# Kernel optimization log

Measured on AMD Instinct MI355X. Metric: run time of the kernel, lower is better.

Reference implementation:

```python
"""One inference step of a hybrid decoder layer: a DSA-style indexed sparse attention branch and a
stick-breaking attention branch run in parallel on the same RMS-normalised input. Each branch is
projected to D_MODEL, the two are merged by per-channel sigmoid gates, and one output projection
follows. A SwiGLU FFN and a final RMSNorm complete the layer.

Inputs
  x_prompt    (BATCH, SEQ, D_MODEL)          new sequences, positions 0..SEQ-1
  x_sample    (DEC_BATCH, DEC_SEQ, D_MODEL)  new tokens at positions PAST_LEN..PAST_LEN+DEC_SEQ-1
  cache_kv_a  (DEPTH, N_POOL, PAGE_SIZE, 2, N_KV_A, HEAD_DIM)     paged [rotary key, value] rows, mixer A
  cache_k_idx (DEPTH, N_POOL, PAGE_SIZE, IDX_DIM)                 paged rotary indexer keys, mixer A
  cache_kv_b  (DEPTH, N_POOL, PAGE_SIZE, 2, N_HEADS_B, HEAD_DIM)  paged [key, value] rows, mixer B
  page_table  (DEC_BATCH, N_PAGES) int32, logical page -> physical page
  weights (leading DEPTH axis) and the final norm gain.

Returns
  (y_prompt, y_sample, new_kv_a_prompt, new_k_idx_prompt, new_kv_b_prompt,
   new_kv_a_sample, new_k_idx_sample, new_kv_b_sample)
  y_prompt           (BATCH, SEQ, D_MODEL)
  y_sample           (DEC_BATCH, DEC_SEQ, D_MODEL)
  new_kv_a_prompt    (DEPTH, BATCH, SEQ, 2, N_KV_A, HEAD_DIM)
  new_k_idx_prompt   (DEPTH, BATCH, SEQ, IDX_DIM)
  new_kv_b_prompt    (DEPTH, BATCH, SEQ, 2, N_HEADS_B, HEAD_DIM)
  new_kv_a_sample    (DEPTH, DEC_BATCH, DEC_SEQ, 2, N_KV_A, HEAD_DIM)
  new_k_idx_sample   (DEPTH, DEC_BATCH, DEC_SEQ, IDX_DIM)
  new_kv_b_sample    (DEPTH, DEC_BATCH, DEC_SEQ, 2, N_HEADS_B, HEAD_DIM)
  These are per-token rows in the trailing layout of the paged caches.
"""
import jax, jax.numpy as jnp
from jax import lax

D_MODEL = 1024
BATCH = 4
SEQ = 4096
DEPTH = 1
DEC_BATCH = 32
DEC_SEQ = 4
PAST_LEN = 8192
PAGE_SIZE = 128

HEAD_DIM = 64
N_HEADS_A = 8
N_KV_A = 2
GROUP_A = N_HEADS_A // N_KV_A
N_IDX_HEADS = 8
IDX_DIM = 64
TOPK_MAX = 256
N_HEADS_B = 8
Q_A_W = N_HEADS_A * HEAD_DIM
KV_A_W = 2 * N_KV_A * HEAD_DIM
Q_I_W = N_IDX_HEADS * IDX_DIM
Q_B_W = N_HEADS_B * HEAD_DIM
KV_B_W = 2 * N_HEADS_B * HEAD_DIM
IN_W = Q_A_W + KV_A_W + Q_I_W + IDX_DIM + N_IDX_HEADS + Q_B_W + KV_B_W + 2 * D_MODEL
D_FF = -(-8 * D_MODEL // (3 * 256)) * 256
ROPE_THETA = 10000.0
QBLK = 128
RMS_EPS = 1e-6


def _rmsnorm(x, g):
    x32 = x.astype(jnp.float32)
    y = x32 * lax.rsqrt(jnp.mean(x32 * x32, axis=-1, keepdims=True) + RMS_EPS)
    return (y * g.astype(jnp.float32)).astype(x.dtype)


def _rope(x, pos):
    half = x.shape[-1] // 2
    inv_freq = ROPE_THETA ** (-jnp.arange(half, dtype=jnp.float32) / half)
    ang = pos.astype(jnp.float32)[:, None] * inv_freq[None, :]
    cos = jnp.cos(ang)[:, None, :]
    sin = jnp.sin(ang)[:, None, :]
    x1 = x[..., :half].astype(jnp.float32)
    x2 = x[..., half:].astype(jnp.float32)
    return jnp.concatenate([x1 * cos - x2 * sin, x2 * cos + x1 * sin], axis=-1).astype(x.dtype)


def _project(xn, w_in, pos):
    b, t, _ = xn.shape
    y = xn @ w_in
    sizes = (Q_A_W, KV_A_W, Q_I_W, IDX_DIM, N_IDX_HEADS, Q_B_W, KV_B_W)
    offs = []
    acc = 0
    for s in sizes:
        acc += s
        offs.append(acc)
    p = jnp.split(y, offs, axis=-1)
    q_a = _rope(p[0].reshape(b, t, N_HEADS_A, HEAD_DIM), pos)
    kv = p[1].reshape(b, t, 2, N_KV_A, HEAD_DIM)
    kv_a = jnp.stack([_rope(kv[:, :, 0], pos), kv[:, :, 1]], axis=2)
    q_i = _rope(p[2].reshape(b, t, N_IDX_HEADS, IDX_DIM), pos)
    k_i = _rope(p[3].reshape(b, t, 1, IDX_DIM), pos)[:, :, 0]
    w_i = p[4] * (N_IDX_HEADS ** -0.5)
    q_b = p[5].reshape(b, t, N_HEADS_B, HEAD_DIM)
    kv_b = p[6].reshape(b, t, 2, N_HEADS_B, HEAD_DIM)
    gates = jax.nn.sigmoid(p[7].astype(jnp.float32)).astype(xn.dtype).reshape(b, t, 2, D_MODEL)
    return q_a, kv_a, q_i, k_i, w_i, q_b, kv_b, gates


def _dsa_block(qpos, q_a, q_i, w_i, kv_a, k_i):
    b, tb = q_a.shape[:2]
    n_keys = k_i.shape[1]
    n_sel = max(1, min(TOPK_MAX, n_keys // 4))
    rel = jax.nn.relu(jnp.einsum('bthe,bse->bths', q_i, k_i).astype(jnp.float32))
    score = jnp.einsum('bth,bths->bts', w_i.astype(jnp.float32), rel) * (IDX_DIM ** -0.5)
    kpos = jnp.arange(n_keys, dtype=jnp.int32)
    causal = kpos[None, :] <= qpos[:, None]
    score = jnp.where(causal[None], score, -jnp.inf)
    _, idx = lax.top_k(score, n_sel)
    valid = idx <= qpos[None, :, None]
    sel = jax.vmap(lambda rows, ii: rows[ii])(kv_a, idx)
    qg = q_a.reshape(b, tb, N_KV_A, GROUP_A, HEAD_DIM)
    s = jnp.einsum('btcgd,btncd->btcgn', qg, sel[:, :, :, 0]).astype(jnp.float32) * (HEAD_DIM ** -0.5)
    s = jnp.where(valid[:, :, None, None, :], s, -jnp.inf)
    p = jax.nn.softmax(s, axis=-1).astype(q_a.dtype)
    o = jnp.einsum('btcgn,btncd->btcgd', p, sel[:, :, :, 1])
    return o.reshape(b, tb, Q_A_W)


def _sb_block(qpos, q_b, kv_b):
    b, tb = q_b.shape[:2]
    n_keys = kv_b.shape[1]
    z = jnp.einsum('bthd,bshd->bhts', q_b, kv_b[:, :, 0]).astype(jnp.float32) * (HEAD_DIM ** -0.5)
    kpos = jnp.arange(n_keys, dtype=jnp.int32)
    strict = (kpos[None, :] < qpos[:, None])[None, None]
    log_beta = jax.nn.log_sigmoid(z)
    log_rest = jnp.where(strict, log_beta - z, 0.0)
    later = lax.cumsum(log_rest, axis=3, reverse=True) - log_rest
    a = jnp.where(strict, jnp.exp(log_beta + later), 0.0)
    o = jnp.einsum('bhts,bshd->bthd', a.astype(q_b.dtype), kv_b[:, :, 1])
    return o.reshape(b, tb, Q_B_W)


def _sweep(fn, pos, *qs):
    t = pos.shape[0]
    if t % QBLK != 0 or t <= QBLK:
        return fn(pos, *qs)
    nb = t // QBLK

    def split(a):
        return jnp.moveaxis(a.reshape(a.shape[0], nb, QBLK, *a.shape[2:]), 1, 0)

    out = lax.map(lambda args: fn(*args), (pos.reshape(nb, QBLK),) + tuple(split(a) for a in qs))
    out = jnp.moveaxis(out, 0, 1)
    return out.reshape(out.shape[0], t, *out.shape[3:])


def _mixers(pos, q_a, kv_a_ctx, q_i, k_i_ctx, w_i, q_b, kv_b_ctx, gates, w_br_a, w_br_b, w_o):
    o_a = _sweep(lambda qp, qa, qi, wi: _dsa_block(qp, qa, qi, wi, kv_a_ctx, k_i_ctx), pos, q_a, q_i, w_i)
    o_b = _sweep(lambda qp, qb: _sb_block(qp, qb, kv_b_ctx), pos, q_b)
    merged = gates[:, :, 0] * (o_a @ w_br_a) + gates[:, :, 1] * (o_b @ w_br_b)
    return merged @ w_o


def _ffn(h, w_gate, w_up, w_down):
    return (jax.nn.silu(h @ w_gate) * (h @ w_up)) @ w_down


def _gather_pages(pool, page_table):
    rows = pool[page_table]
    b, n_pages, page = rows.shape[:3]
    return rows.reshape(b, n_pages * page, *rows.shape[3:])


def setup_inputs(seed: int = 0) -> dict:
    key = jax.random.key(seed)
    ks = jax.random.split(key, 20)
    f32 = jnp.float32
    n_pages = PAST_LEN // PAGE_SIZE
    n_used = DEC_BATCH * n_pages
    n_pool = n_used + max(1, n_used // 4)

    def nrm(k, shape, scale=1.0):
        return jax.random.normal(k, shape, f32) * scale

    page_table = jax.random.permutation(ks[5], n_pool)[:n_used].reshape(DEC_BATCH, n_pages).astype(jnp.int32)
    return {
        'x_prompt': nrm(ks[0], (BATCH, SEQ, D_MODEL)),
        'x_sample': nrm(ks[1], (DEC_BATCH, DEC_SEQ, D_MODEL)),
        'cache_kv_a': nrm(ks[2], (DEPTH, n_pool, PAGE_SIZE, 2, N_KV_A, HEAD_DIM)),
        'cache_k_idx': nrm(ks[3], (DEPTH, n_pool, PAGE_SIZE, IDX_DIM)),
        'cache_kv_b': nrm(ks[4], (DEPTH, n_pool, PAGE_SIZE, 2, N_HEADS_B, HEAD_DIM)),
        'page_table': page_table,
        'w_in': nrm(ks[6], (DEPTH, D_MODEL, IN_W), D_MODEL ** -0.5),
        'w_br_a': nrm(ks[7], (DEPTH, Q_A_W, D_MODEL), Q_A_W ** -0.5),
        'w_br_b': nrm(ks[8], (DEPTH, Q_B_W, D_MODEL), Q_B_W ** -0.5),
        'w_o': nrm(ks[9], (DEPTH, D_MODEL, D_MODEL), D_MODEL ** -0.5),
        'norm_attn': 1.0 + nrm(ks[10], (DEPTH, D_MODEL), 0.01),
        'norm_ffn': 1.0 + nrm(ks[11], (DEPTH, D_MODEL), 0.01),
        'w_ffn_gate': nrm(ks[12], (DEPTH, D_MODEL, D_FF), D_MODEL ** -0.5),
        'w_ffn_up': nrm(ks[13], (DEPTH, D_MODEL, D_FF), D_MODEL ** -0.5),
        'w_ffn_down': nrm(ks[14], (DEPTH, D_FF, D_MODEL), D_FF ** -0.5),
        'norm_final': 1.0 + nrm(ks[15], (D_MODEL,), 0.01),
    }


def reference(x_prompt, x_sample, cache_kv_a, cache_k_idx, cache_kv_b, page_table, w_in, w_br_a, w_br_b,
              w_o, norm_attn, norm_ffn, w_ffn_gate, w_ffn_up, w_ffn_down, norm_final):
    pos_p = jnp.arange(x_prompt.shape[1], dtype=jnp.int32)
    past_len = page_table.shape[1] * cache_kv_a.shape[2]
    pos_s = past_len + jnp.arange(x_sample.shape[1], dtype=jnp.int32)
    hp, hs = x_prompt, x_sample
    kv_a_p, k_i_p, kv_b_p, kv_a_s, k_i_s, kv_b_s = [], [], [], [], [], []
    for layer in range(DEPTH):
        xn = _rmsnorm(hp, norm_attn[layer])
        q_a, kv_a, q_i, k_i, w_i, q_b, kv_b, gates = _project(xn, w_in[layer], pos_p)
        hp = hp + _mixers(pos_p, q_a, kv_a, q_i, k_i, w_i, q_b, kv_b, gates,
                          w_br_a[layer], w_br_b[layer], w_o[layer])
        hp = hp + _ffn(_rmsnorm(hp, norm_ffn[layer]), w_ffn_gate[layer], w_ffn_up[layer], w_ffn_down[layer])
        kv_a_p.append(kv_a)
        k_i_p.append(k_i)
        kv_b_p.append(kv_b)

        xn = _rmsnorm(hs, norm_attn[layer])
        q_a, kv_a, q_i, k_i, w_i, q_b, kv_b, gates = _project(xn, w_in[layer], pos_s)
        kv_a_ctx = jnp.concatenate([_gather_pages(cache_kv_a[layer], page_table), kv_a], axis=1)
        k_i_ctx = jnp.concatenate([_gather_pages(cache_k_idx[layer], page_table), k_i], axis=1)
        kv_b_ctx = jnp.concatenate([_gather_pages(cache_kv_b[layer], page_table), kv_b], axis=1)
        hs = hs + _mixers(pos_s, q_a, kv_a_ctx, q_i, k_i_ctx, w_i, q_b, kv_b_ctx, gates,
                          w_br_a[layer], w_br_b[layer], w_o[layer])
        hs = hs + _ffn(_rmsnorm(hs, norm_ffn[layer]), w_ffn_gate[layer], w_ffn_up[layer], w_ffn_down[layer])
        kv_a_s.append(kv_a)
        k_i_s.append(k_i)
        kv_b_s.append(kv_b)
    y_prompt = _rmsnorm(hp, norm_final)
    y_sample = _rmsnorm(hs, norm_final)
    return (y_prompt, y_sample, jnp.stack(kv_a_p), jnp.stack(k_i_p), jnp.stack(kv_b_p),
            jnp.stack(kv_a_s), jnp.stack(k_i_s), jnp.stack(kv_b_s))
```

## Files before the change

kernel.hip:

```cpp
#include <hip/hip_runtime.h>
#include <cstdio>
#include <cstdint>

#define LAS __attribute__((address_space(3)))
#define GAS __attribute__((address_space(1)))
typedef _Float16 f16;
typedef _Float16 half8 __attribute__((ext_vector_type(8)));
typedef _Float16 half4 __attribute__((ext_vector_type(4)));
typedef _Float16 half2v __attribute__((ext_vector_type(2)));
typedef float f32x2 __attribute__((ext_vector_type(2)));
typedef float f32x4 __attribute__((ext_vector_type(4)));
typedef float f32x16 __attribute__((ext_vector_type(16)));
typedef unsigned u32x4 __attribute__((ext_vector_type(4)));
typedef unsigned u32x2 __attribute__((ext_vector_type(2)));
typedef short s16x4 __attribute__((ext_vector_type(4)));

namespace pg8 {
constexpr int BM = 256, BK = 64, HALF = 128, HTB = HALF * BK * 2  , STAGE_BYTES = 8 * HTB, NXCD = 8, WGM = 8;

__host__ __device__ __forceinline__ int lds_byte(int r, int c) { const int st = (r >> 4) * 2 + (c >> 5), rr = r & 15, cc = c & 31, ob = rr * 64 + cc * 2; return st * 1024 + (ob ^ (((ob >> 9) & 1) << 5)); }
__host__ __device__ __forceinline__ void stage_rc(int b, int& R, int& C) { const int st = b / 1024, sb = b % 1024, swz = sb ^ (((sb >> 9) & 1) << 5); R = (st >> 1) * 16 + swz / 64; C = (st & 1) * 32 + (swz % 64) / 2; }
__host__ __device__ __forceinline__ int perm32(int rho) { const int n = rho >> 4, i = rho & 15; return 8 * (i >> 2) + 4 * n + (i & 3); }

struct Unit { int pm, pn, ka, kb, sub; };
struct Gemm { const f16* A; const f16* Bt; int lda, ldb, K; };

struct StaticOrder {
    int nM, nN, nwg, G, c;
    __host__ __device__ void init(int M, int N, int G_, int c_) { nM = M / BM; nN = N / BM; nwg = nM * nN; G = G_; c = c_; }
    __host__ __device__ bool next(int i, Unit& u) const {
        const long L = (long)i * G + c; if (L >= nwg) return false;
        int wgid = (int)L; { const int q = nwg / NXCD, r = nwg % NXCD, xcd = wgid % NXCD, off = wgid / NXCD; wgid = (xcd < r ? xcd * (q + 1) : r * (q + 1) + (xcd - r) * q) + off; }
        const int nig = WGM * nN, gid = wgid / nig, fm = gid * WGM, gsz = (nM - fm) < WGM ? (nM - fm) : WGM;
        u.pm = fm + ((wgid % nig) % gsz); u.pn = (wgid % nig) / gsz; u.ka = 0; u.kb = 0; u.sub = 1; return true;
    }
};
struct PairOrder {
    StaticOrder S; int K;
    __host__ __device__ bool next(int i, Unit& u) const { if (!S.next(i >> 1, u)) return false; u.sub = i & 1; u.ka = u.kb = (i & 1) * K; return true; }
};

template <class Epi, class Sched, bool ALIGN_EPI = false>
__device__ __forceinline__ void gemm_phase(LAS unsigned char* lds, const Gemm g, const Sched& S, const Epi& E) {
    const int tid = threadIdx.x, wid = __builtin_amdgcn_readfirstlane(tid >> 6), lane = tid & 63, wr = wid >> 2, wc = wid & 3, fr = lane & 15, fq = lane >> 4;
    const int nt = g.K / BK;
    unsigned voffA[2], voffB[2];
#pragma unroll
    for (int i = 0; i < 2; ++i) { int R, C; stage_rc(tid * 16 + i * 8192, R, C); const int Rb = (R & ~31) + perm32(R & 31);
        voffA[i] = (unsigned)(R * g.lda + C) * 2u; voffB[i] = (unsigned)(Rb * g.ldb + C) * 2u; }
    const size_t kstep = (size_t)(BK * 2);
    const size_t hstepA = (size_t)HALF * g.lda * 2, hstepB = (size_t)HALF * g.ldb * 2;
    const size_t tstepA = 2 * hstepA, tstepB = 2 * hstepB;
    const unsigned ldsw = (unsigned)wid * 1024u;
    const int aoff = lds_byte(wr * 64 + fr, fq * 8), boff = lds_byte(wc * 32 + fr, fq * 8);
#define PG8_SA(b, h) (((b) * 2 + (h)) * HTB)
#define PG8_SB(b, h) ((4 + (b) * 2 + (h)) * HTB)
#define PG8_STAGE(bufoff, gbase, voff) do { _Pragma("unroll") for (int _i = 0; _i < 2; ++_i) \
        __builtin_amdgcn_global_load_lds((const unsigned*)((const char*)(gbase) + (voff)[_i]), (LAS unsigned*)(lds + (bufoff) + ldsw + _i * 8192), 16, 0, 0); } while (0)
#define PG8_LDA(dst, b, h) do { _Pragma("unroll") for (int m = 0; m < 4; ++m) _Pragma("unroll") for (int k = 0; k < 2; ++k) dst[m][k] = *(const LAS half8*)(lds + PG8_SA(b, h) + aoff + m * 2048 + k * 1024); } while (0)
#define PG8_LDB(dst, b, h) do { _Pragma("unroll") for (int n = 0; n < 2; ++n) _Pragma("unroll") for (int k = 0; k < 2; ++k) dst[n][k] = *(const LAS half8*)(lds + PG8_SB(b, h) + boff + n * 2048 + k * 1024); } while (0)
#define PG8_MMA(ai, bj, At, Bt) do { __builtin_amdgcn_s_setprio(1); _Pragma("unroll") for (int m = 0; m < 4; ++m) _Pragma("unroll") for (int n = 0; n < 2; ++n) _Pragma("unroll") for (int k = 0; k < 2; ++k) \
        acc[ai][bj][m][n] = __builtin_amdgcn_mfma_f32_16x16x32_f16(Bt[n][k], At[m][k], acc[ai][bj][m][n], 0, 0, 0); __builtin_amdgcn_s_setprio(0); } while (0)
#define PG8_WAIT_V(n) asm volatile("s_waitcnt vmcnt(" #n ")" ::: "memory")
#define PG8_WAIT_L(n) asm volatile("s_waitcnt lgkmcnt(" #n ")" ::: "memory")
#define PG8_BAR __builtin_amdgcn_s_barrier()
#define PG8_SCHED __builtin_amdgcn_sched_barrier(0)
#define PG8_ZERO() do { _Pragma("unroll") for (int a = 0; a < 2; ++a) _Pragma("unroll") for (int b = 0; b < 2; ++b) _Pragma("unroll") for (int m = 0; m < 4; ++m) _Pragma("unroll") for (int n = 0; n < 2; ++n) acc[a][b][m][n] = (f32x4){0.f, 0.f, 0.f, 0.f}; } while (0)
    Unit cur, nxt; int ui = 0;
    if (!S.next(0, cur)) return;
    f32x4 acc[2][2][4][2];
    PG8_ZERO();
    half8 At[4][2], B0[2][2], B1[2][2];
    const char* cA = (const char*)g.A + (size_t)cur.pm * tstepA + (size_t)cur.ka * 2; const char* cB = (const char*)g.Bt + (size_t)cur.pn * tstepB + (size_t)cur.kb * 2;
    PG8_STAGE(PG8_SB(0, 0), cB, voffB); PG8_STAGE(PG8_SB(0, 1), cB + hstepB, voffB); PG8_STAGE(PG8_SA(0, 0), cA, voffA); PG8_STAGE(PG8_SA(0, 1), cA + hstepA, voffA);
    if (wr == 1) PG8_BAR;
    PG8_WAIT_V(2); PG8_BAR;
    PG8_STAGE(PG8_SB(1, 0), cB + kstep, voffB); PG8_STAGE(PG8_SA(1, 0), cA + kstep, voffA); PG8_STAGE(PG8_SB(1, 1), cB + hstepB + kstep, voffB);
    PG8_WAIT_V(6); PG8_BAR;
    for (;;) {
        const bool has_next = S.next(ui + 1, nxt);
        const char* nA = has_next ? (const char*)g.A + (size_t)nxt.pm * tstepA + (size_t)nxt.ka * 2 : cA; const char* nB = has_next ? (const char*)g.Bt + (size_t)nxt.pn * tstepB + (size_t)nxt.kb * 2 : cB;
        for (int t = 0; t < nt; t += 2) {
            const bool last = (t == nt - 2);
            const char* a1 = cA + (size_t)(t + 1) * kstep;
            const char* a2 = last ? nA : cA + (size_t)(t + 2) * kstep; const char* b2 = last ? nB : cB + (size_t)(t + 2) * kstep;
            const char* a3 = a2 + kstep; const char* b3 = b2 + kstep;
            PG8_LDB(B0, 0, 0); PG8_LDB(B1, 0, 1); PG8_SCHED; PG8_LDA(At, 0, 0); PG8_STAGE(PG8_SA(1, 1), a1 + hstepA, voffA);
            PG8_WAIT_V(8); PG8_WAIT_L(0); PG8_BAR; PG8_MMA(0, 0, At, B0); PG8_MMA(0, 1, At, B1); PG8_BAR; PG8_SCHED;
            PG8_LDA(At, 0, 1); PG8_STAGE(PG8_SB(0, 0), b2, voffB); PG8_STAGE(PG8_SB(0, 1), b2 + hstepB, voffB); PG8_STAGE(PG8_SA(0, 0), a2, voffA);
            PG8_WAIT_V(8); PG8_WAIT_L(0); PG8_BAR; PG8_MMA(1, 0, At, B0); PG8_MMA(1, 1, At, B1); PG8_BAR; PG8_SCHED;
            PG8_LDB(B0, 1, 0); PG8_LDB(B1, 1, 1); PG8_SCHED; PG8_LDA(At, 1, 0); PG8_STAGE(PG8_SA(0, 1), a2 + hstepA, voffA);
            PG8_WAIT_V(8); PG8_WAIT_L(0); PG8_BAR; PG8_MMA(0, 0, At, B0); PG8_MMA(0, 1, At, B1); PG8_BAR; PG8_SCHED;
            PG8_LDA(At, 1, 1); PG8_STAGE(PG8_SB(1, 0), b3, voffB); PG8_STAGE(PG8_SB(1, 1), b3 + hstepB, voffB); PG8_STAGE(PG8_SA(1, 0), a3, voffA);
            PG8_WAIT_V(8); PG8_WAIT_L(0); PG8_BAR; PG8_MMA(1, 0, At, B0); PG8_MMA(1, 1, At, B1); PG8_BAR; PG8_SCHED;
        }
        if constexpr (ALIGN_EPI) { if (wr == 0) PG8_BAR; }
        E(acc, cur, wr, wc, fr, fq);
        if (!has_next) break;
        if (E.zero_after(cur)) PG8_ZERO();
        cur = nxt; cA = nA; cB = nB; ++ui;
        if constexpr (ALIGN_EPI) { if (wr == 1) PG8_BAR; }
    }
    PG8_WAIT_V(0);
    if constexpr (!ALIGN_EPI) { if (wr == 0) PG8_BAR; }
    PG8_BAR;
#undef PG8_SA
#undef PG8_SB
#undef PG8_STAGE
#undef PG8_LDA
#undef PG8_LDB
#undef PG8_MMA
#undef PG8_WAIT_V
#undef PG8_WAIT_L
#undef PG8_BAR
#undef PG8_SCHED
#undef PG8_ZERO
}
}
#define MK_N_LAUNCHES 1

constexpr int DM = 1024, NB = 4, SEQ = 4096, DECB = 32, DECS = 4, PAST = 8192, PAGE = 128, NPAGES = PAST / PAGE;
constexpr int MP = NB * SEQ, MS = DECB * DECS, MR = MP + MS, MT = 16640;
constexpr int HD = 64, IN_W = 4936, NIN = 5120, DFF = 2816, NGU = 2 * DFF, TOPK = 256;
constexpr int NKS = PAST + DECS;
constexpr float RMS_EPS = 1e-6f;
constexpr int NROPE = SEQ + DECS;
constexpr size_t O_Y_P = 0, O_Y_S = O_Y_P + (size_t)MP * DM, O_KVA_P = O_Y_S + (size_t)MS * DM, O_KI_P = O_KVA_P + (size_t)MP * 256, O_KVB_P = O_KI_P + (size_t)MP * 64,
                 O_KVA_S = O_KVB_P + (size_t)MP * 1024, O_KI_S = O_KVA_S + (size_t)MS * 256, O_KVB_S = O_KI_S + (size_t)MS * 64, O_END = O_KVB_S + (size_t)MS * 1024;
static_assert(O_END == 39100416, "d_out size");

constexpr size_t MiB = 1u << 20;
constexpr size_t al(size_t x) { return (x + MiB - 1) / MiB * MiB; }
constexpr size_t WS_CTL = 0, CTL_ZERO_BYTES = 1 * MiB;
constexpr size_t WS_WIN = 2 * MiB;
constexpr size_t WS_WBR = WS_WIN + al((size_t)NIN * DM * 2);
constexpr size_t WS_WO = WS_WBR + al((size_t)DM * DM * 2);
constexpr size_t WS_WGU = WS_WO + al((size_t)DM * DM * 2);
constexpr size_t WS_WDN = WS_WGU + al((size_t)NGU * DM * 2);
constexpr size_t WS_ROPE = WS_WDN + al((size_t)DM * DFF * 2);
constexpr size_t WS_RSTD1 = WS_ROPE + al((size_t)NROPE * 32 * 8);
constexpr size_t WS_SS2 = WS_RSTD1 + al((size_t)MT * 4);
constexpr size_t WS_SS3 = WS_SS2 + al((size_t)MT * 16 * 4);
constexpr size_t WS_XH = WS_SS3 + al((size_t)MT * 16 * 4);
constexpr size_t WS_QA = WS_XH + al((size_t)MT * DM * 2);
constexpr size_t WS_KA = WS_QA + al((size_t)MT * 512 * 2);
constexpr size_t WS_VA = WS_KA + al((size_t)MT * 128 * 2);
constexpr size_t WS_QI = WS_VA + al((size_t)MT * 128 * 2);
constexpr size_t WS_KI = WS_QI + al((size_t)MT * 512 * 2);
constexpr size_t WS_WI = WS_KI + al((size_t)MT * 64 * 2);
constexpr size_t WS_QB = WS_WI + al((size_t)MT * 8 * 4);
constexpr size_t WS_KB = WS_QB + al((size_t)MT * 512 * 2);
constexpr size_t WS_VB = WS_KB + al((size_t)MT * 512 * 2);
constexpr size_t WS_G = WS_VB + al((size_t)MT * 512 * 2);
constexpr size_t WS_OAB = WS_G + al((size_t)MT * 2048 * 2);
constexpr size_t WS_MG = WS_OAB + al((size_t)MT * DM * 2);
constexpr size_t WS_H = WS_MG + al((size_t)MT * DM * 2);
constexpr size_t WS_HH = WS_H + al((size_t)MT * DM * 4);
constexpr size_t WS_ACT = WS_HH + al((size_t)MT * DM * 2);
constexpr size_t WS_END = WS_ACT + al((size_t)MT * DFF * 2);
constexpr int CW_QUEUE = 64;
constexpr int CW_BAR = 4096;

constexpr int RING_BYTES = 131072;
constexpr int LDS_BYTES = 163840;
constexpr int MISC_OFF = LDS_BYTES - 256;
constexpr int NWAVES = 8;

#define RLX_AGENT __ATOMIC_RELAXED, __HIP_MEMORY_SCOPE_AGENT
#define LDS_WAIT() asm volatile("s_waitcnt lgkmcnt(0)" ::: "memory")
#define VM_WAIT() asm volatile("s_waitcnt vmcnt(0)" ::: "memory")

#define XB_TMO      128
#define XB_XCNT(j)  (256  + 64 * (j))
#define XB_XSUB(j)  (1280 + 64 * (j))
#define XB_XGEN(j)  (2304 + 64 * (j))
#define XB_TOP      3328
#define XB_TOPGEN   3392
#define XCD_BAR_WORDS 3456
#define XB_SPIN_CAP (1u << 18)

__device__ __forceinline__ unsigned xb_ld(unsigned* p)              { return __hip_atomic_load(p, __ATOMIC_RELAXED, __HIP_MEMORY_SCOPE_AGENT); }
__device__ __forceinline__ unsigned xb_add(unsigned* p, unsigned v) { return __hip_atomic_fetch_add(p, v, __ATOMIC_RELAXED, __HIP_MEMORY_SCOPE_AGENT); }
__device__ __forceinline__ unsigned xb_xcc_id() { return (unsigned)__builtin_amdgcn_s_getreg((3 << 11) | 20) & 0xFu; }
#define XB_SPIN(cond, bar) do { unsigned _sp = 0; while (cond) { __builtin_amdgcn_s_sleep(1); \
    if ((++_sp & 255u) == 0u) { if (xb_ld(&(bar)[XB_TMO])) break; if (_sp > XB_SPIN_CAP) { atomicAdd(&(bar)[XB_TMO], 1u); break; } } } } while (0)

struct XcdBarrier { unsigned* bar; unsigned x; volatile LAS unsigned* st; };

__device__ __forceinline__ XcdBarrier xcd_barrier_post(unsigned* bar, volatile LAS unsigned* st) {
    XcdBarrier b; b.bar = bar; b.x = xb_xcc_id(); b.st = st;
    if (threadIdx.x == 0) (void)xb_add(&bar[XB_XCNT(b.x)], 1u);
    return b;
}
__device__ __forceinline__ void xcd_barrier_complete(unsigned* bar, unsigned x, unsigned& nloc, unsigned& nx) {
    const unsigned G = gridDim.x * gridDim.y * gridDim.z;
    unsigned sum, cnt, mine, sp = 0u;
    for (;;) {
        sum = 0u; cnt = 0u; mine = 0u;
#pragma unroll
        for (unsigned j = 0; j < 16; ++j) { const unsigned c = xb_ld(&bar[XB_XCNT(j)]); sum += c; cnt += (c > 0u) ? 1u : 0u; mine = (j == x) ? c : mine; }
        if (sum == G) break;
        __builtin_amdgcn_s_sleep(1);
        if ((++sp & 255u) == 0u) { if (xb_ld(&bar[XB_TMO])) break; if (sp > XB_SPIN_CAP) { atomicAdd(&bar[XB_TMO], 1u); break; } }
    }
    nloc = mine > 0u ? mine : 1u; nx = cnt > 0u ? cnt : 1u;
}
__device__ __forceinline__ void xcd_barrier(const XcdBarrier& b) {
    asm volatile("s_waitcnt vmcnt(0)" ::: "memory");
    __syncthreads();
    if (threadIdx.x == 0) {
        unsigned* bar = b.bar;
        __builtin_amdgcn_s_waitcnt(0);
        unsigned nloc = b.st[0], nx = b.st[1];
        if (nloc == 0u) { xcd_barrier_complete(bar, b.x, nloc, nx); b.st[0] = nloc; b.st[1] = nx; }
        const unsigned old = xb_add(&bar[XB_XSUB(b.x)], 1u);
        const unsigned gen = old / nloc;
        if (old + 1u == (gen + 1u) * nloc) {
            __builtin_amdgcn_fence(__ATOMIC_RELEASE, "agent");
            asm volatile("s_waitcnt vmcnt(0)" ::: "memory");
            const unsigned og = xb_add(&bar[XB_TOP], 1u);
            const unsigned tg = og / nx;
            if (og + 1u == (tg + 1u) * nx) xb_add(&bar[XB_TOPGEN], 1u);
            else XB_SPIN(xb_ld(&bar[XB_TOPGEN]) == tg, bar);
            __builtin_amdgcn_fence(__ATOMIC_ACQUIRE, "agent");
            xb_add(&bar[XB_XGEN(b.x)], 1u);
            asm volatile("s_waitcnt vmcnt(0)" ::: "memory");
        } else {
            XB_SPIN(xb_ld(&bar[XB_XGEN(b.x)]) == gen, bar);
            __builtin_amdgcn_fence(__ATOMIC_ACQUIRE, "agent");
            asm volatile("s_waitcnt vmcnt(0)" ::: "memory");
        }
    }
    __syncthreads();
}

struct Params {
    const float *x_p, *x_s, *c_kva, *c_ki, *c_kvb; const int* pt;
    const float *w_in, *w_bra, *w_brb, *w_o, *g_attn, *g_ffn, *w_gate, *w_up, *w_down, *g_final;
    float* out; unsigned char* ws;
    int ph_lo, ph_hi;
};
struct Frame {
    LAS unsigned char* lds; volatile LAS unsigned* MISC; unsigned* ctl;
    int tid, lane, wave, G, bx;
};
__device__ __forceinline__ float wave_sum(float v) {
#pragma unroll
    for (int o = 1; o < 64; o <<= 1) v += __shfl_xor(v, o);
    return v;
}
__device__ __forceinline__ unsigned pkh(float lo, float hi) { half2v h = {(f16)lo, (f16)hi}; return __builtin_bit_cast(unsigned, h); }
__device__ __forceinline__ u32x4 pk8(const float* v) { u32x4 w; w.x = pkh(v[0], v[1]); w.y = pkh(v[2], v[3]); w.z = pkh(v[4], v[5]); w.w = pkh(v[6], v[7]); return w; }
__host__ __device__ __forceinline__ int in_col(int hs, int d) { return hs < 21 ? hs * 64 + d : (hs == 21 ? 1344 + d : 1352 + (hs - 22) * 64 + d); }

__device__ __forceinline__ void tr_item(const float* __restrict__ W, int ldw, int k0, int L0, int nvalid, const float* __restrict__ scale, f16* dst, int lddst, LAS float* scr, int lane) {
#pragma unroll 8
    for (int i = 0; i < 32; ++i) { const int kk = 2 * i + (lane >> 5), c = lane & 31; float v = 0.f;
        if (c < nvalid) { v = W[(size_t)(k0 + kk) * ldw + L0 + c]; if (scale) v *= scale[k0 + kk]; }
        scr[kk * 33 + c] = v; }
    LDS_WAIT(); asm volatile("" ::: "memory");
    const int c8 = lane & 7;
#pragma unroll
    for (int j = 0; j < 4; ++j) { const int n = (lane >> 3) + 8 * j; const LAS float* s = scr + (8 * c8) * 33 + n;
        u32x4 o; o.x = pkh(s[0 * 33], s[1 * 33]); o.y = pkh(s[2 * 33], s[3 * 33]); o.z = pkh(s[4 * 33], s[5 * 33]); o.w = pkh(s[6 * 33], s[7 * 33]);
        *(u32x4*)(dst + (size_t)n * lddst + 8 * c8) = o; }
    LDS_WAIT(); asm volatile("" ::: "memory");
}

__device__ __forceinline__ void p0_prologue(const Frame& F, const Params& P) {
    unsigned char* ws = P.ws;
    LAS float* scr = (LAS float*)(F.lds + F.wave * 16384);
    const int gw = F.bx * NWAVES + F.wave, NGW = F.G * NWAVES;
    constexpr int I_IN = 16 * (NIN / 32), I_BR = 8 * 32, I_O = 16 * 32, I_GU = 16 * (NGU / 32), I_DN = (DFF / 64) * 32;
    constexpr int NITEMS = I_IN + 2 * I_BR + I_O + I_GU + I_DN;
    for (int it = gw; it < NITEMS; it += NGW) {
        int r = it;
        if (r < I_IN) { const int nb = r % (NIN / 32), kb = r / (NIN / 32), n0 = 32 * nb, pn = n0 >> 8, bj = (n0 >> 7) & 1, wc = (n0 >> 5) & 3, hs = 4 * pn + wc;
            const int nvalid = hs == 21 ? (bj == 0 ? 8 : 0) : (hs < 78 ? 32 : 0);
            tr_item(P.w_in, IN_W, 64 * kb, in_col(hs < 78 ? hs : 0, 32 * bj), nvalid, P.g_attn, (f16*)(ws + WS_WIN) + (size_t)n0 * DM + 64 * kb, DM, scr, F.lane); continue; }
        r -= I_IN;
        if (r < I_BR) { const int nb = r % 32, kb = r / 32; tr_item(P.w_bra, DM, 64 * kb, 32 * nb, 32, nullptr, (f16*)(ws + WS_WBR) + (size_t)(32 * nb) * DM + 64 * kb, DM, scr, F.lane); continue; }
        r -= I_BR;
        if (r < I_BR) { const int nb = r % 32, kb = r / 32; tr_item(P.w_brb, DM, 64 * kb, 32 * nb, 32, nullptr, (f16*)(ws + WS_WBR) + (size_t)(32 * nb) * DM + 512 + 64 * kb, DM, scr, F.lane); continue; }
        r -= I_BR;
        if (r < I_O) { const int nb = r % 32, kb = r / 32; tr_item(P.w_o, DM, 64 * kb, 32 * nb, 32, nullptr, (f16*)(ws + WS_WO) + (size_t)(32 * nb) * DM + 64 * kb, DM, scr, F.lane); continue; }
        r -= I_O;
        if (r < I_GU) { const int nb = r % (NGU / 32), kb = r / (NGU / 32), n0 = 32 * nb, pn = n0 >> 8, bj = (n0 >> 7) & 1, j0 = n0 & 127;
            tr_item(bj ? P.w_up : P.w_gate, DFF, 64 * kb, 128 * pn + j0, 32, P.g_ffn, (f16*)(ws + WS_WGU) + (size_t)n0 * DM + 64 * kb, DM, scr, F.lane); continue; }
        r -= I_GU;
        { const int nb = r % 32, kb = r / 32; tr_item(P.w_down, DM, 64 * kb, 32 * nb, 32, nullptr, (f16*)(ws + WS_WDN) + (size_t)(32 * nb) * DFF + 64 * kb, DFF, scr, F.lane); }
    }
    float* rstd1 = (float*)(ws + WS_RSTD1);
    for (int m = gw; m < MT; m += NGW) {
        u32x2* o8 = (u32x2*)((f16*)(ws + WS_XH) + (size_t)m * DM) + F.lane;
        if (m < MR) {
            const float* xrow = m < MP ? P.x_p + (size_t)m * DM : P.x_s + (size_t)(m - MP) * DM;
            const f32x4* xr = (const f32x4*)xrow + F.lane;
            f32x4 v[4]; float s = 0.f;
#pragma unroll
            for (int j = 0; j < 4; ++j) { v[j] = xr[64 * j]; s += (v[j].x * v[j].x + v[j].y * v[j].y) + (v[j].z * v[j].z + v[j].w * v[j].w); }
            s = wave_sum(s);
            if (F.lane == 0) rstd1[m] = 1.0f / sqrtf(s * (1.0f / DM) + RMS_EPS);
#pragma unroll
            for (int j = 0; j < 4; ++j) o8[64 * j] = (u32x2){pkh(v[j].x, v[j].y), pkh(v[j].z, v[j].w)};
        } else {
            if (F.lane == 0) rstd1[m] = 0.f;
#pragma unroll
            for (int j = 0; j < 4; ++j) o8[64 * j] = (u32x2){0u, 0u};
        }
    }
    f32x2* rope = (f32x2*)(ws + WS_ROPE);
    for (int e = F.bx * (NWAVES * 64) + F.tid; e < NROPE * 32; e += F.G * NWAVES * 64) {
        const int p = e >> 5, i = e & 31, pos = p < SEQ ? p : PAST + (p - SEQ);
        const float inv = (float)exp2(-(double)i * (13.287712379549449 / 32.0));
        const float ang = (float)pos * inv;
        const double a = (double)ang, n = rint(a * 0.15915494309189535);
        double r = fma(-n, 6.283185307179586, a); r = fma(-n, 2.4492935982947064e-16, r);
        rope[e] = (f32x2){cosf((float)r), sinf((float)r)};
    }
}
__device__ __forceinline__ void ld8(const f32x4 (&a)[2], float* v) { v[0] = a[0][0]; v[1] = a[0][1]; v[2] = a[0][2]; v[3] = a[0][3]; v[4] = a[1][0]; v[5] = a[1][1]; v[6] = a[1][2]; v[7] = a[1][3]; }
__device__ __forceinline__ void st8f(float* p, const float* v) { *(f32x4*)p = (f32x4){v[0], v[1], v[2], v[3]}; *(f32x4*)(p + 4) = (f32x4){v[4], v[5], v[6], v[7]}; }
__device__ __forceinline__ void st8h(f16* p, const float* v) { *(u32x4*)p = pk8(v); }
__device__ __forceinline__ void ld8h(const f16* p, float* v) { const half8 h = *(const half8*)p;
#pragma unroll
    for (int i = 0; i < 8; ++i) v[i] = (float)h[i]; }
#define EPI_CALL_ROWS() _Pragma("unroll") for (int ai = 0; ai < 2; ++ai) _Pragma("unroll") for (int m = 0; m < 4; ++m) row_op(acc[ai][0][m], acc[ai][1][m], u.pm * 256 + ai * 128 + wr * 64 + m * 16 + fr, u, wc, fq)

struct EpiInProj {
    const float* rstd; const f32x2* rope; float* out; unsigned char* ws;
    __device__ __forceinline__ bool zero_after(const pg8::Unit&) const { return true; }
    __device__ __forceinline__ void row_op(f32x4 (&a0)[2], f32x4 (&a1)[2], int row, const pg8::Unit& u, int wc, int fq) const {
        const int hs = 4 * u.pn + wc, d0 = 8 * fq;
        if (hs >= 78 || row >= MR) return;
        bool do_rope = false; int func = 0  ;
        size_t o32p = 0, o32s = 0; int p32 = 0; bool has32 = false;
        f16* o16 = nullptr; int p16 = 0;
        if (hs < 8)        { do_rope = true; o16 = (f16*)(ws + WS_QA) + hs * 64; p16 = 512; }
        else if (hs < 10)  { do_rope = true; o16 = (f16*)(ws + WS_KA) + (hs - 8) * 64; p16 = 128; has32 = true; o32p = O_KVA_P + (hs - 8) * 64; o32s = O_KVA_S + (hs - 8) * 64; p32 = 256; }
        else if (hs < 12)  { o16 = (f16*)(ws + WS_VA) + (hs - 10) * 64; p16 = 128; has32 = true; o32p = O_KVA_P + 128 + (hs - 10) * 64; o32s = O_KVA_S + 128 + (hs - 10) * 64; p32 = 256; }
        else if (hs < 20)  { do_rope = true; o16 = (f16*)(ws + WS_QI) + (hs - 12) * 64; p16 = 512; }
        else if (hs == 20) { do_rope = true; o16 = (f16*)(ws + WS_KI); p16 = 64; has32 = true; o32p = O_KI_P; o32s = O_KI_S; p32 = 64; }
        else if (hs == 21) { func = 2; }
        else if (hs < 30)  { o16 = (f16*)(ws + WS_QB) + (hs - 22) * 64; p16 = 512; }
        else if (hs < 38)  { o16 = (f16*)(ws + WS_KB) + (hs - 30) * 64; p16 = 512; has32 = true; o32p = O_KVB_P + (hs - 30) * 64; o32s = O_KVB_S + (hs - 30) * 64; p32 = 1024; }
        else if (hs < 46)  { o16 = (f16*)(ws + WS_VB) + (hs - 38) * 64; p16 = 512; has32 = true; o32p = O_KVB_P + 512 + (hs - 38) * 64; o32s = O_KVB_S + 512 + (hs - 38) * 64; p32 = 1024; }
        else               { func = 1; o16 = (f16*)(ws + WS_G) + (hs - 46) * 64; p16 = 2048; }
        const float rs = rstd[row];
        float v1[8], v2[8]; ld8(a0, v1); ld8(a1, v2);
#pragma unroll
        for (int i = 0; i < 8; ++i) { v1[i] *= rs; v2[i] *= rs; }
        if (func == 2) { if (fq == 0) { float* w = (float*)(ws + WS_WI) + (size_t)row * 8;
#pragma unroll
            for (int i = 0; i < 8; ++i) v1[i] *= 0.35355339059327373f; st8f(w, v1); } return; }
        if (do_rope) {
            const int pidx = row < MP ? (row & (SEQ - 1)) : SEQ + ((row - MP) & (DECS - 1));
            const f32x4* rp = (const f32x4*)(rope + (size_t)pidx * 32 + d0);
#pragma unroll
            for (int j = 0; j < 4; ++j) { const f32x4 cs = rp[j];
                const float x0 = v1[2 * j], y0 = v2[2 * j], x1 = v1[2 * j + 1], y1 = v2[2 * j + 1];
                v1[2 * j] = x0 * cs[0] - y0 * cs[1]; v2[2 * j] = y0 * cs[0] + x0 * cs[1];
                v1[2 * j + 1] = x1 * cs[2] - y1 * cs[3]; v2[2 * j + 1] = y1 * cs[2] + x1 * cs[3]; }
        }
        if (func == 1) {
#pragma unroll
            for (int i = 0; i < 8; ++i) { v1[i] = fmaxf(1.0f / (1.0f + __expf(-v1[i])), 6.0e-8f); v2[i] = fmaxf(1.0f / (1.0f + __expf(-v2[i])), 6.0e-8f); }
        }
        if (has32) { float* o = out + (row < MP ? o32p + (size_t)row * p32 : o32s + (size_t)(row - MP) * p32) + d0; st8f(o, v1); st8f(o + 32, v2); }
        f16* oh = o16 + (size_t)row * p16 + d0; st8h(oh, v1); st8h(oh + 32, v2);
    }
    __device__ __forceinline__ void operator()(f32x4 (&acc)[2][2][4][2], const pg8::Unit& u, int wr, int wc, int fr, int fq) const { EPI_CALL_ROWS(); }
};

struct EpiBranch {
    const f16* G; f16* MG;
    __device__ __forceinline__ bool zero_after(const pg8::Unit& u) const { return u.sub != 0; }
    __device__ __forceinline__ void row_op(f32x4 (&a0)[2], f32x4 (&a1)[2], int row, const pg8::Unit& u, int wc, int fq) const {
        if (row >= MR) return;
#pragma unroll
        for (int bj = 0; bj < 2; ++bj) { const int col = u.pn * 256 + bj * 128 + wc * 32 + 8 * fq; f32x4 (&a)[2] = bj ? a1 : a0;
            float g1[8]; ld8h(G + (size_t)row * 2048 + 1024 + col, g1);
            if (u.sub == 0) { float g0[8]; ld8h(G + (size_t)row * 2048 + col, g0);
#pragma unroll
                for (int i = 0; i < 8; ++i) a[i >> 2][i & 3] *= g0[i] / g1[i];
            } else { float v[8]; ld8(a, v);
#pragma unroll
                for (int i = 0; i < 8; ++i) v[i] *= g1[i];
                st8h(MG + (size_t)row * DM + col, v); }
        }
    }
    __device__ __forceinline__ void operator()(f32x4 (&acc)[2][2][4][2], const pg8::Unit& u, int wr, int wc, int fr, int fq) const { EPI_CALL_ROWS(); }
};

struct EpiWo {
    const float *x_p, *x_s; float* H; f16* HH; float* SS;
    __device__ __forceinline__ bool zero_after(const pg8::Unit&) const { return true; }
    __device__ __forceinline__ void row_op(f32x4 (&a0)[2], f32x4 (&a1)[2], int row, const pg8::Unit& u, int wc, int fq) const {
        float ss = 0.f;
        if (row < MR) { const float* xr = row < MP ? x_p + (size_t)row * DM : x_s + (size_t)(row - MP) * DM;
#pragma unroll
            for (int bj = 0; bj < 2; ++bj) { const int col = u.pn * 256 + bj * 128 + wc * 32 + 8 * fq;
                float v[8]; ld8(bj ? a1 : a0, v); const f32x4 x0 = *(const f32x4*)(xr + col), x1 = *(const f32x4*)(xr + col + 4);
#pragma unroll
                for (int i = 0; i < 4; ++i) { v[i] += x0[i]; v[4 + i] += x1[i]; }
#pragma unroll
                for (int i = 0; i < 8; ++i) ss += v[i] * v[i];
                st8f(H + (size_t)row * DM + col, v); st8h(HH + (size_t)row * DM + col, v); } }
        ss += __shfl_xor(ss, 16); ss += __shfl_xor(ss, 32);
        if (fq == 0 && row < MR) SS[(size_t)row * 16 + u.pn * 4 + wc] = ss;
    }
    __device__ __forceinline__ void operator()(f32x4 (&acc)[2][2][4][2], const pg8::Unit& u, int wr, int wc, int fr, int fq) const { EPI_CALL_ROWS(); }
};

__device__ __forceinline__ float rstd_from_parts(const float* SS, int row) {
    const f32x4* p = (const f32x4*)(SS + (size_t)row * 16); const f32x4 a = p[0], b = p[1], c = p[2], d = p[3];
    const float s = ((a[0] + a[1]) + (a[2] + a[3])) + ((b[0] + b[1]) + (b[2] + b[3])) + ((c[0] + c[1]) + (c[2] + c[3])) + ((d[0] + d[1]) + (d[2] + d[3]));
    return 1.0f / sqrtf(s * (1.0f / DM) + RMS_EPS);
}

struct EpiGateUp {
    const float* SS; f16* ACT;
    __device__ __forceinline__ bool zero_after(const pg8::Unit&) const { return true; }
    __device__ __forceinline__ void row_op(f32x4 (&a0)[2], f32x4 (&a1)[2], int row, const pg8::Unit& u, int wc, int fq) const {
        if (row >= MR) return;
        const float rs = rstd_from_parts(SS, row);
        float g[8], up[8], a[8]; ld8(a0, g); ld8(a1, up);
#pragma unroll
        for (int i = 0; i < 8; ++i) { const float gg = g[i] * rs; a[i] = gg * (up[i] * rs) / (1.0f + __expf(-gg)); }
        st8h(ACT + (size_t)row * DFF + u.pn * 128 + wc * 32 + 8 * fq, a);
    }
    __device__ __forceinline__ void operator()(f32x4 (&acc)[2][2][4][2], const pg8::Unit& u, int wr, int wc, int fr, int fq) const { EPI_CALL_ROWS(); }
};

struct EpiDown {
    const float* H; float* out; float* SS;
    __device__ __forceinline__ bool zero_after(const pg8::Unit&) const { return true; }
    __device__ __forceinline__ void row_op(f32x4 (&a0)[2], f32x4 (&a1)[2], int row, const pg8::Unit& u, int wc, int fq) const {
        float ss = 0.f;
        if (row < MR) { float* yr = out + (row < MP ? O_Y_P + (size_t)row * DM : O_Y_S + (size_t)(row - MP) * DM);
#pragma unroll
            for (int bj = 0; bj < 2; ++bj) { const int col = u.pn * 256 + bj * 128 + wc * 32 + 8 * fq;
                float v[8]; ld8(bj ? a1 : a0, v); const f32x4 h0 = *(const f32x4*)(H + (size_t)row * DM + col), h1 = *(const f32x4*)(H + (size_t)row * DM + col + 4);
#pragma unroll
                for (int i = 0; i < 4; ++i) { v[i] += h0[i]; v[4 + i] += h1[i]; }
#pragma unroll
                for (int i = 0; i < 8; ++i) ss += v[i] * v[i];
                st8f(yr + col, v); } }
        ss += __shfl_xor(ss, 16); ss += __shfl_xor(ss, 32);
        if (fq == 0 && row < MR) SS[(size_t)row * 16 + u.pn * 4 + wc] = ss;
    }
    __device__ __forceinline__ void operator()(f32x4 (&acc)[2][2][4][2], const pg8::Unit& u, int wr, int wc, int fr, int fq) const { EPI_CALL_ROWS(); }
};

#define SG_STEP(K_) do { const half8 x_ = *(const half8*)(ap + (K_)); \
        const half8 w0_ = *(const half8*)(wp + (K_)), w1_ = *(const half8*)(wp + (size_t)4 * g.ldb + (K_)), w2_ = *(const half8*)(wp + (size_t)128 * g.ldb + (K_)), w3_ = *(const half8*)(wp + (size_t)132 * g.ldb + (K_)); \
        a[0] = __builtin_amdgcn_mfma_f32_16x16x32_f16(w0_, x_, a[0], 0, 0, 0); a[1] = __builtin_amdgcn_mfma_f32_16x16x32_f16(w1_, x_, a[1], 0, 0, 0); \
        a[2] = __builtin_amdgcn_mfma_f32_16x16x32_f16(w2_, x_, a[2], 0, 0, 0); a[3] = __builtin_amdgcn_mfma_f32_16x16x32_f16(w3_, x_, a[3], 0, 0, 0); } while (0)
template <class Epi> __device__ __forceinline__ void small_gemm_wg(LAS unsigned char* lds, const pg8::Gemm& g, const Epi& E, int tile0, int tstride, int ntiles, int nsub, int wave, int lane) {
    asm volatile("" : "+v"(lane));
    const int fr = lane & 15, fq = lane >> 4, kw = g.K / 8;
    LAS f32x4* red = (LAS f32x4*)lds;
#pragma unroll 1
    for (int t = tile0; t < ntiles; t += tstride) {
        const int m = t & 3, wc = (t >> 2) & 3, wr = (t >> 4) & 1, pn = t >> 5;
        const int row = MP + 64 * wr + 16 * m + fr;
        const f16* ap = g.A + (size_t)row * g.lda + 8 * fq;
        const f16* wp = g.Bt + (size_t)(256 * pn + 32 * wc + 8 * (fr >> 2) + (fr & 3)) * g.ldb + 8 * fq;
        pg8::Unit u; u.pm = MP / 256; u.pn = pn; u.ka = u.kb = 0; u.sub = 1;
        f32x4 tot0[2], tot1[2];
        tot0[0] = tot0[1] = tot1[0] = tot1[1] = (f32x4){0.f, 0.f, 0.f, 0.f};
#pragma unroll 1
        for (int sub = 0; sub < nsub; ++sub) {
            f32x4 a[4];
            a[0] = a[1] = a[2] = a[3] = (f32x4){0.f, 0.f, 0.f, 0.f};
            int k = sub * g.K + wave * kw; const int kend = k + kw;
#pragma unroll 1
            for (; k + 128 <= kend; k += 128) { SG_STEP(k); SG_STEP(k + 32); SG_STEP(k + 64); SG_STEP(k + 96); }
#pragma unroll 1
            for (; k < kend; k += 32) SG_STEP(k);
            if (wave > 0) {
#pragma unroll
                for (int i = 0; i < 4; ++i) red[((wave - 1) * 4 + i) * 64 + lane] = a[i]; }
            LDS_WAIT(); __syncthreads();
            if (wave == 0) {
#pragma unroll
                for (int w = 0; w < 7; ++w)
#pragma unroll
                    for (int i = 0; i < 4; ++i) a[i] += red[(w * 4 + i) * 64 + lane];
                tot0[0] += a[0]; tot0[1] += a[1]; tot1[0] += a[2]; tot1[1] += a[3];
                u.sub = nsub == 2 ? sub : 1;
                E.row_op(tot0, tot1, row, u, wc, fq);
            }
            __syncthreads();
        }
    }
}
#undef SG_STEP
constexpr int SCP_P = 8224, SCP_S = 16448, HIST_OFF = 131584, HIST_PITCH = 1040, IDXL_OFF = HIST_OFF + 16 * HIST_PITCH, IDXL_PITCH = 544, WBUF = 9216, VPITCH = 144;
static_assert(IDXL_OFF + 16 * IDXL_PITCH <= MISC_OFF && 8 * WBUF <= HIST_OFF && 16 * SCP_P <= HIST_OFF && 4 * SCP_S <= HIST_OFF, "attention LDS map");
constexpr float LOG2E = 1.4426950408889634f, LN2 = 0.6931471805599453f;

__device__ __forceinline__ f32x4 mfma16(half8 a, half8 b, f32x4 c) { return __builtin_amdgcn_mfma_f32_16x16x32_f16(a, b, c, 0, 0, 0); }
__device__ __forceinline__ f32x16 mfma32(half8 a, half8 b, f32x16 c) { return __builtin_amdgcn_mfma_f32_32x32x16_f16(a, b, c, 0, 0, 0); }
__device__ __forceinline__ half8 cvt8(f32x4 a, f32x4 b) { half8 h; h[0] = (f16)a[0]; h[1] = (f16)a[1]; h[2] = (f16)a[2]; h[3] = (f16)a[3]; h[4] = (f16)b[0]; h[5] = (f16)b[1]; h[6] = (f16)b[2]; h[7] = (f16)b[3]; return h; }
template <int OFF> __device__ __forceinline__ half4 tr_read(unsigned lds_addr) { s16x4 r; asm volatile("ds_read_b64_tr_b16 %0, %1 offset:%2\n\ts_waitcnt lgkmcnt(0)" : "=&v"(r) : "v"(lds_addr), "n"(OFF) : "memory"); return __builtin_bit_cast(half4, r); }
#define LAUNDER(x) asm volatile("" : "+v"(x))
template <int O0, int O1, int O2, int O3, int O4, int O5, int O6, int O7> __device__ __forceinline__ void tr_read8(unsigned a, half4 (&r)[8]) {
    s16x4 d0, d1, d2, d3, d4, d5, d6, d7;
    asm volatile("ds_read_b64_tr_b16 %0, %8 offset:%9\n\tds_read_b64_tr_b16 %1, %8 offset:%10\n\tds_read_b64_tr_b16 %2, %8 offset:%11\n\tds_read_b64_tr_b16 %3, %8 offset:%12\n\t"
                 "ds_read_b64_tr_b16 %4, %8 offset:%13\n\tds_read_b64_tr_b16 %5, %8 offset:%14\n\tds_read_b64_tr_b16 %6, %8 offset:%15\n\tds_read_b64_tr_b16 %7, %8 offset:%16\n\ts_waitcnt lgkmcnt(0)"
                 : "=&v"(d0), "=&v"(d1), "=&v"(d2), "=&v"(d3), "=&v"(d4), "=&v"(d5), "=&v"(d6), "=&v"(d7)
                 : "v"(a), "n"(O0), "n"(O1), "n"(O2), "n"(O3), "n"(O4), "n"(O5), "n"(O6), "n"(O7) : "memory");
    r[0] = __builtin_bit_cast(half4, d0); r[1] = __builtin_bit_cast(half4, d1); r[2] = __builtin_bit_cast(half4, d2); r[3] = __builtin_bit_cast(half4, d3);
    r[4] = __builtin_bit_cast(half4, d4); r[5] = __builtin_bit_cast(half4, d5); r[6] = __builtin_bit_cast(half4, d6); r[7] = __builtin_bit_cast(half4, d7);
}
__device__ __forceinline__ half8 cat4(half4 lo, half4 hi) { return __builtin_shufflevector(lo, hi, 0, 1, 2, 3, 4, 5, 6, 7); }
__device__ __forceinline__ unsigned lds_addr_of(LAS const void* p) { return (unsigned)(size_t)p; }
__device__ __forceinline__ unsigned tokey(unsigned h) { return (h & 0x8000u) ? (~h & 0xFFFFu) : (h | 0x8000u); }

__device__ __forceinline__ void find_bin(LAS unsigned* hist, unsigned need, int lane, unsigned& bin, unsigned& above) {
    const u32x4 c = *(LAS u32x4*)(hist + 4 * lane);
    const unsigned s = c.x + c.y + c.z + c.w; unsigned S = s;
#pragma unroll
    for (int off = 1; off < 64; off <<= 1) { const unsigned t = __shfl_down(S, off); if (lane + off < 64) S += t; }
    const unsigned ab = S - s;
    const unsigned long long mk = __ballot((ab < need) && (S >= need));
    const int L = mk ? __ffsll((long long)mk) - 1 : 0;
    unsigned cum = ab, b = 4 * lane, a = ab; bool found = false;
#pragma unroll
    for (int e = 3; e >= 0; --e) { const unsigned ce = c[e]; if (!found && cum + ce >= need) { b = 4 * lane + e; a = cum; found = true; } cum += ce; }
    bin = __shfl(b, L); above = __shfl(a, L);
}
__device__ __forceinline__ int topk_select(LAS const unsigned short* row, int n, LAS unsigned* hist, LAS unsigned short* idxo, int lane) {
    LAUNDER(lane);
    if (n <= TOPK) { for (int i = lane; i < n; i += 64) idxo[i] = (unsigned short)i; LDS_WAIT(); return n; }
    unsigned B1 = 0, ab1 = 0, B2 = 0, ab2 = 0;
    find_bin(hist, (unsigned)TOPK, lane, B1, ab1);
    LDS_WAIT(); asm volatile("" ::: "memory");
    *(LAS u32x4*)(hist + 4 * lane) = (u32x4){0u, 0u, 0u, 0u};
    LDS_WAIT(); asm volatile("" ::: "memory");
#pragma unroll 1
    for (int base = 0; base < n; base += 512) { const int i0 = base + 8 * lane;
        if (i0 < n) { const u32x4 v = *(LAS const u32x4*)(row + i0);
#pragma unroll
            for (int e = 0; e < 8; ++e) { const unsigned k = tokey((v[e >> 1] >> (16 * (e & 1))) & 0xFFFFu);
                if ((i0 + e < n) && (k >> 8) == B1) __hip_atomic_fetch_add(hist + (k & 255u), 1u, __ATOMIC_RELAXED, __HIP_MEMORY_SCOPE_WORKGROUP); } } }
    LDS_WAIT(); asm volatile("" ::: "memory");
    find_bin(hist, (unsigned)TOPK - ab1, lane, B2, ab2);
    LDS_WAIT(); asm volatile("" ::: "memory");
    const unsigned T = (B1 << 8) | B2, r2 = (unsigned)TOPK - ab1 - ab2;
    int pos = 0; unsigned ties = 0;
#define WPREFIX(cnt, excl, total) do { unsigned e_ = 0, t_ = 0; _Pragma("unroll") for (int b_ = 0; b_ < 4; ++b_) { const unsigned long long m_ = __ballot(((cnt) >> b_) & 1u); \
        e_ += __builtin_amdgcn_mbcnt_hi((unsigned)(m_ >> 32), __builtin_amdgcn_mbcnt_lo((unsigned)m_, 0u)) << b_; t_ += (unsigned)__popcll(m_) << b_; } (excl) = e_; (total) = t_; } while (0)
#pragma unroll 1
    for (int base = 0; base < n; base += 512) { const int i0 = base + 8 * lane;
        u32x4 v = (u32x4){0u, 0u, 0u, 0u}; if (i0 < n) v = *(LAS const u32x4*)(row + i0);
        unsigned gtm = 0, eqm = 0;
#pragma unroll
        for (int e = 0; e < 8; ++e) { const unsigned k = tokey((v[e >> 1] >> (16 * (e & 1))) & 0xFFFFu); const bool in = i0 + e < n; gtm |= (in && k > T) ? (1u << e) : 0u; eqm |= (in && k == T) ? (1u << e) : 0u; }
        unsigned selm = gtm;
        if (__ballot(eqm != 0u)) { unsigned ex, tot; const unsigned ce = (unsigned)__popc(eqm); WPREFIX(ce, ex, tot);
            unsigned tb = ties + ex;
#pragma unroll
            for (int e = 0; e < 8; ++e) if ((eqm >> e) & 1u) { if (tb < r2) selm |= 1u << e; ++tb; }
            ties += tot; }
        unsigned ex, tot; const unsigned cs = (unsigned)__popc(selm); WPREFIX(cs, ex, tot);
        int p = pos + (int)ex;
#pragma unroll
        for (int e = 0; e < 8; ++e) if ((selm >> e) & 1u) { idxo[p] = (unsigned short)(i0 + e); ++p; }
        pos += (int)tot; }
#undef WPREFIX
    LDS_WAIT();
    return pos;
}

struct KvSrc {
    const f16 *KA, *VA; const float *cache, *newrows; const int* pt; int rowbase;
};
template <bool SAMPLE> struct KvFrag;
template <> struct KvFrag<false> {
    half8 v;
    __device__ __forceinline__ void load(const KvSrc& S, int key, int kv, int off) { v = *(const half8*)((kv ? S.VA : S.KA) + (size_t)(S.rowbase + key) * 128 + off); }
    __device__ __forceinline__ half8 get() const { return v; }
};
template <> struct KvFrag<true> {
    f32x4 a, b;
    __device__ __forceinline__ void load(const KvSrc& S, int key, int kv, int off) {
        const int kc = key < PAST ? key : PAST - 1;
        const float* p = (key < PAST ? S.cache + ((size_t)S.pt[kc >> 7] * PAGE + (kc & (PAGE - 1))) * 256 : S.newrows + (size_t)(key - PAST) * 256) + kv * 128 + off;
        a = *(const f32x4*)p; b = *(const f32x4*)(p + 4); }
    __device__ __forceinline__ half8 get() const { return cvt8(a, b); }
};
template <bool SAMPLE> __device__ __forceinline__ void dsa_pair(const KvSrc& S, LAS const unsigned short* idx, int cnt, const f16* QA, int qrow, int c, LAS unsigned char* vbuf, f16* OAB, int lane) {
    LAUNDER(lane);
    const int fr = lane & 15, fq = lane >> 4;
    half8 B0, B1;
#pragma unroll
    for (int i = 0; i < 8; ++i) { B0[i] = (f16)0.f; B1[i] = (f16)0.f; }
    if (fr < 4) { const f16* q = QA + (size_t)qrow * 512 + (4 * c + fr) * 64; B0 = *(const half8*)(q + 8 * fq); B1 = *(const half8*)(q + 32 + 8 * fq); }
    f32x4 s[16];
    constexpr int GBK = SAMPLE ? 4 : 16;
#pragma unroll
    for (int gb = 0; gb < 16; gb += GBK) {
        KvFrag<SAMPLE> A[GBK][2];
#pragma unroll
        for (int j = 0; j < GBK; ++j) { const int slot = 16 * (gb + j) + fr, key = idx[slot < cnt ? slot : cnt - 1];
            A[j][0].load(S, key, 0, c * 64 + 8 * fq); A[j][1].load(S, key, 0, c * 64 + 32 + 8 * fq); }
#pragma unroll
        for (int j = 0; j < GBK; ++j) { s[gb + j] = mfma16(A[j][0].get(), B0, (f32x4){0.f, 0.f, 0.f, 0.f}); s[gb + j] = mfma16(A[j][1].get(), B1, s[gb + j]); }
    }
    constexpr int NVB = SAMPLE ? 1 : 4;
    KvFrag<SAMPLE> Vr[NVB][8];
    if (!SAMPLE) {
#pragma unroll
        for (int ch = 0; ch < 4; ++ch)
#pragma unroll
            for (int i = 0; i < 8; ++i) { const int slot = 64 * ch + (lane >> 3) + 8 * i, key = idx[slot < cnt ? slot : cnt - 1]; Vr[ch % NVB][i].load(S, key, 1, c * 64 + 8 * (lane & 7)); }
        asm volatile("" ::: "memory");
    }
    float mx = -INFINITY;
#pragma unroll
    for (int g = 0; g < 16; ++g)
#pragma unroll
        for (int e = 0; e < 4; ++e) { const float v = (16 * g + 4 * fq + e < cnt) ? s[g][e] * (0.125f * LOG2E) : -INFINITY; s[g][e] = v; mx = fmaxf(mx, v); }
    mx = fmaxf(mx, __shfl_xor(mx, 16)); mx = fmaxf(mx, __shfl_xor(mx, 32));
    float l = 0.f;
#pragma unroll
    for (int g = 0; g < 16; ++g)
#pragma unroll
        for (int e = 0; e < 4; ++e) { const float p = __builtin_amdgcn_exp2f(s[g][e] - mx); s[g][e] = p; l += p; }
    l += __shfl_xor(l, 16); l += __shfl_xor(l, 32);
    f32x4 o[4];
#pragma unroll
    for (int dt = 0; dt < 4; ++dt) o[dt] = (f32x4){0.f, 0.f, 0.f, 0.f};
    const unsigned vb = lds_addr_of(vbuf) + (unsigned)((4 * fq + (fr >> 2)) * VPITCH + (fr & 3) * 8);
    LAS unsigned char* vw = vbuf + (lane >> 3) * VPITCH + (lane & 7) * 16;
#pragma unroll
    for (int ch = 0; ch < 4; ++ch) {
        if (SAMPLE) {
#pragma unroll
            for (int i = 0; i < 8; ++i) { const int slot = 64 * ch + (lane >> 3) + 8 * i, key = idx[slot < cnt ? slot : cnt - 1]; Vr[0][i].load(S, key, 1, c * 64 + 8 * (lane & 7)); }
        }
#pragma unroll
        for (int i = 0; i < 8; ++i) *(LAS half8*)(vw + 8 * i * VPITCH) = Vr[ch % NVB][i].get();
        LDS_WAIT(); asm volatile("" ::: "memory");
#pragma unroll
        for (int ksl = 0; ksl < 2; ++ksl) { const int ks = 2 * ch + ksl;
            half8 pf;
#pragma unroll
            for (int j = 0; j < 4; ++j) { pf[j] = (f16)s[2 * ks][j]; pf[4 + j] = (f16)s[2 * ks + 1][j]; }
            half4 t[8];
            if (ksl) tr_read8<32 * VPITCH, 48 * VPITCH, 32 * VPITCH + 32, 48 * VPITCH + 32, 32 * VPITCH + 64, 48 * VPITCH + 64, 32 * VPITCH + 96, 48 * VPITCH + 96>(vb, t);
            else     tr_read8<0, 16 * VPITCH, 32, 16 * VPITCH + 32, 64, 16 * VPITCH + 64, 96, 16 * VPITCH + 96>(vb, t);
#pragma unroll
            for (int dt = 0; dt < 4; ++dt) o[dt] = mfma16(cat4(t[2 * dt], t[2 * dt + 1]), pf, o[dt]);
        }
        asm volatile("" ::: "memory");
    }
    if (fr < 4) { const float il = 1.0f / l; f16* op = OAB + (size_t)qrow * 1024 + (4 * c + fr) * 64 + 4 * fq;
#pragma unroll
        for (int dt = 0; dt < 4; ++dt) *(u32x2*)(op + 16 * dt) = (u32x2){pkh(o[dt][0] * il, o[dt][1] * il), pkh(o[dt][2] * il, o[dt][3] * il)}; }
}

template <bool SAMPLE> __device__ __forceinline__ void idx_unit(const Frame& F, const Params& P, int bs, int tt, int smask = 7) {
    unsigned char* ws = P.ws;
    int lane = F.lane; LAUNDER(lane);
    const int wave = F.wave, fr = lane & 15, fq = lane >> 4;
    const f16* QI = (const f16*)(ws + WS_QI); const f16* KI = (const f16*)(ws + WS_KI); const float* WI = (const float*)(ws + WS_WI);
    const int t0 = SAMPLE ? 0 : 16 * tt, rowbase = SAMPLE ? MP + 4 * bs : bs * SEQ;
    const int qrow_l = SAMPLE ? rowbase + (fr < 4 ? fr : 3) : rowbase + t0 + fr;
    constexpr int SCP = SAMPLE ? SCP_S : SCP_P;
    for (int i = F.tid; i < 16 * HIST_PITCH / 4; i += NWAVES * 64) ((LAS unsigned*)(F.lds + HIST_OFF))[i] = 0u;
    LDS_WAIT(); __syncthreads();
    {
        half8 Bq[8][2]; float w[8];
#pragma unroll
        for (int h = 0; h < 8; ++h) { const f16* q = QI + (size_t)qrow_l * 512 + h * 64; Bq[h][0] = *(const half8*)(q + 8 * fq); Bq[h][1] = *(const half8*)(q + 32 + 8 * fq); w[h] = WI[(size_t)qrow_l * 8 + h] * 0.125f; }
        const int ng = SAMPLE ? (PAST / 16 + 1) : tt + 1, nit = (ng + 4 * NWAVES - 1) / (4 * NWAVES);
        const int* pt = P.pt + bs * NPAGES;
        const float* newki = P.out + O_KI_S + (size_t)bs * (DECS * 64);
#pragma unroll 1
        for (int it = 0; it < nit; ++it) {
            const int g0 = 4 * (wave + NWAVES * it);
            half8 Ah[4][2]; f32x4 Af[4][4];
#pragma unroll
            for (int j = 0; j < 4; ++j) { const int g = (g0 + j < ng) ? g0 + j : ng - 1;
                if (SAMPLE) { const int key = 16 * g + fr, kc = key < PAST ? key : PAST - 1, kn = key - PAST;
                    const float* p = (key < PAST ? P.c_ki + ((size_t)pt[kc >> 7] * PAGE + (kc & (PAGE - 1))) * 64 : newki + (kn < DECS ? kn : DECS - 1) * 64) + 8 * fq;
                    Af[j][0] = *(const f32x4*)p; Af[j][1] = *(const f32x4*)(p + 4); Af[j][2] = *(const f32x4*)(p + 32); Af[j][3] = *(const f32x4*)(p + 36); }
                else { const f16* k = KI + (size_t)(rowbase + 16 * g + fr) * 64 + 8 * fq; Ah[j][0] = *(const half8*)k; Ah[j][1] = *(const half8*)(k + 32); } }
#pragma unroll
            for (int j = 0; j < 4; ++j) {
                const half8 A0 = SAMPLE ? cvt8(Af[j][0], Af[j][1]) : Ah[j][0], A1 = SAMPLE ? cvt8(Af[j][2], Af[j][3]) : Ah[j][1];
                f32x4 sc = (f32x4){0.f, 0.f, 0.f, 0.f};
#pragma unroll
                for (int h = 0; h < 8; ++h) { f32x4 sv = mfma16(A0, Bq[h][0], (f32x4){0.f, 0.f, 0.f, 0.f}); sv = mfma16(A1, Bq[h][1], sv);
#pragma unroll
                    for (int e = 0; e < 4; ++e) sc[e] = fmaf(w[h], fmaxf(sv[e], 0.f), sc[e]); }
                if (g0 + j < ng && (!SAMPLE || fr < 4)) { const unsigned w0 = pkh(sc[0], sc[1]), w1 = pkh(sc[2], sc[3]);
                    *(LAS u32x2*)(F.lds + fr * SCP + (16 * (g0 + j) + 4 * fq) * 2) = (u32x2){w0, w1};
                    const int kb = 16 * (g0 + j) + 4 * fq, qp = SAMPLE ? PAST + fr : t0 + fr;
                    LAS unsigned* hq = (LAS unsigned*)(F.lds + HIST_OFF + fr * HIST_PITCH);
                    if (kb + 0 <= qp) __hip_atomic_fetch_add(hq + (tokey(w0 & 0xFFFFu) >> 8), 1u, __ATOMIC_RELAXED, __HIP_MEMORY_SCOPE_WORKGROUP);
                    if (kb + 1 <= qp) __hip_atomic_fetch_add(hq + (tokey(w0 >> 16) >> 8), 1u, __ATOMIC_RELAXED, __HIP_MEMORY_SCOPE_WORKGROUP);
                    if (kb + 2 <= qp) __hip_atomic_fetch_add(hq + (tokey(w1 & 0xFFFFu) >> 8), 1u, __ATOMIC_RELAXED, __HIP_MEMORY_SCOPE_WORKGROUP);
                    if (kb + 3 <= qp) __hip_atomic_fetch_add(hq + (tokey(w1 >> 16) >> 8), 1u, __ATOMIC_RELAXED, __HIP_MEMORY_SCOPE_WORKGROUP); }
            }
        }
    }
    LDS_WAIT(); __syncthreads();
    if (!(smask & 2)) return;
#pragma unroll 1
    for (int qi = wave; qi < (SAMPLE ? 4 : 16); qi += NWAVES) {
        LAS unsigned short* io = (LAS unsigned short*)(F.lds + IDXL_OFF + qi * IDXL_PITCH);
        const int n = SAMPLE ? PAST + qi + 1 : t0 + qi + 1;
        const int cnt = topk_select((LAS const unsigned short*)(F.lds + qi * SCP), n, (LAS unsigned*)(F.lds + HIST_OFF + qi * HIST_PITCH), io, lane);
        if (lane == 0) io[256] = (unsigned short)cnt;
    }
    LDS_WAIT(); __syncthreads();
    if (!(smask & 4)) return;
    KvSrc S; S.KA = (const f16*)(ws + WS_KA); S.VA = (const f16*)(ws + WS_VA); S.cache = P.c_kva; S.newrows = P.out + O_KVA_S + (size_t)bs * (DECS * 256); S.pt = P.pt + bs * NPAGES; S.rowbase = rowbase;
#pragma unroll 1
    for (int p = wave; p < (SAMPLE ? 8 : 32); p += NWAVES) { const int qi = p >> 1, c = p & 1;
        LAS const unsigned short* io = (LAS const unsigned short*)(F.lds + IDXL_OFF + qi * IDXL_PITCH);
        const int cnt = io[256];
        dsa_pair<SAMPLE>(S, io, cnt, (const f16*)(ws + WS_QA), rowbase + t0 + qi, c, F.lds + wave * WBUF, (f16*)(ws + WS_OAB), lane);
    }
}

__device__ __forceinline__ int crow(int reg, int h) { return (reg & 3) + 8 * (reg >> 2) + 4 * h; }
template <bool SAMPLE> __device__ __forceinline__ void sb_item(const Params& P, int bs, int h, int qt, LAS unsigned char* buf, int lane) {
    unsigned char* ws = P.ws;
    const f16* QB = (const f16*)(ws + WS_QB); const f16* KB = (const f16*)(ws + WS_KB); const f16* VB = (const f16*)(ws + WS_VB);
    LAUNDER(lane);
    const int r = lane & 31, h2 = lane >> 5;
    const int qpos = SAMPLE ? PAST + (r < 4 ? r : 3) : 32 * qt + r;
    const int qrow = SAMPLE ? MP + 4 * bs + (r < 4 ? r : 3) : bs * SEQ + qpos;
    half8 Bq[4];
#pragma unroll
    for (int ks = 0; ks < 4; ++ks) Bq[ks] = *(const half8*)(QB + (size_t)qrow * 512 + h * 64 + 16 * ks + 8 * h2);
    f32x16 O0, O1;
#pragma unroll
    for (int i = 0; i < 16; ++i) { O0[i] = 0.f; O1[i] = 0.f; }
    float carry = 0.f;
    LAS unsigned char* kb = buf; LAS unsigned char* vbp = buf + 32 * VPITCH;
    const unsigned vb = lds_addr_of(vbp) + (unsigned)((4 * h2 + ((lane & 15) >> 2)) * VPITCH + (16 * ((lane >> 4) & 1) + 4 * (lane & 3)) * 2);
    const int* pt = P.pt + bs * NPAGES;
    half8 Kh[4], Vh[4]; f32x4 Kf[8], Vf[8];
    const float* newkvb = P.out + O_KVB_S + (size_t)bs * (DECS * 1024);
#define SB_LOAD_TILE(T) do { const int p0_ = 32 * (T); \
        if (SAMPLE) { const size_t ri0 = (T) < PAST / 32 ? (size_t)pt[p0_ >> 7] * PAGE + (p0_ & (PAGE - 1)) : 0; \
            _Pragma("unroll") for (int i = 0; i < 8; ++i) { const int id = lane + 64 * i, kk = id >> 4, cc = id & 15; \
                const float* kp = ((T) < PAST / 32 ? P.c_kvb + (ri0 + kk) * 1024 : newkvb + (kk < DECS ? kk : DECS - 1) * 1024) + h * 64 + 4 * cc; Kf[i] = *(const f32x4*)kp; Vf[i] = *(const f32x4*)(kp + 512); } } \
        else { _Pragma("unroll") for (int i = 0; i < 4; ++i) { const int id = lane + 64 * i, kk = id >> 3, cc = id & 7; const size_t ro = (size_t)(bs * SEQ + p0_ + kk) * 512 + h * 64 + 8 * cc; \
                Kh[i] = *(const half8*)(KB + ro); Vh[i] = *(const half8*)(VB + ro); } } } while (0)
    SB_LOAD_TILE(SAMPLE ? PAST / 32 : qt);
#pragma unroll 1
    for (int tile = SAMPLE ? PAST / 32 : qt; tile >= 0; --tile) {
        const int p0 = 32 * tile;
        if (SAMPLE) {
#pragma unroll
            for (int i = 0; i < 8; ++i) { const int id = lane + 64 * i, kk = id >> 4, cc = id & 15;
                *(LAS u32x2*)(kb + kk * VPITCH + cc * 8) = (u32x2){pkh(Kf[i][0], Kf[i][1]), pkh(Kf[i][2], Kf[i][3])};
                *(LAS u32x2*)(vbp + kk * VPITCH + cc * 8) = (u32x2){pkh(Vf[i][0], Vf[i][1]), pkh(Vf[i][2], Vf[i][3])}; }
        } else {
#pragma unroll
            for (int i = 0; i < 4; ++i) { const int id = lane + 64 * i, kk = id >> 3, cc = id & 7;
                *(LAS half8*)(kb + kk * VPITCH + cc * 16) = Kh[i]; *(LAS half8*)(vbp + kk * VPITCH + cc * 16) = Vh[i]; }
        }
        if (tile > 0) SB_LOAD_TILE(tile - 1);
        LDS_WAIT(); asm volatile("" ::: "memory");
        f32x16 s;
#pragma unroll
        for (int i = 0; i < 16; ++i) s[i] = 0.f;
#pragma unroll
        for (int ks = 0; ks < 4; ++ks) s = mfma32(*(LAS const half8*)(kb + r * VPITCH + (16 * ks + 8 * h2) * 2), Bq[ks], s);
        float sp[16], gs[4], pg[4];
#pragma unroll
        for (int i = 0; i < 16; ++i) { const float z = s[i] * 0.125f; const bool valid = p0 + crow(i, h2) < qpos;
            const float e = __builtin_amdgcn_exp2f(-fabsf(z) * LOG2E);
            const float v = fmaxf(z, 0.f) + __builtin_amdgcn_logf(1.0f + e) * LN2;
            sp[i] = valid ? v : 0.f; s[i] = valid ? z : -INFINITY; }
#pragma unroll
        for (int gi = 0; gi < 4; ++gi) { gs[gi] = (sp[4 * gi] + sp[4 * gi + 1]) + (sp[4 * gi + 2] + sp[4 * gi + 3]); pg[gi] = __shfl_xor(gs[gi], 32); }
        float base = carry;
        float a[16];
#pragma unroll
        for (int gi = 3; gi >= 0; --gi) { float c = base + (h2 == 0 ? pg[gi] : 0.f);
#pragma unroll
            for (int e = 3; e >= 0; --e) { c += sp[4 * gi + e]; a[4 * gi + e] = __builtin_amdgcn_exp2f((s[4 * gi + e] - c) * LOG2E); }
            base += gs[gi] + pg[gi]; }
        carry = base;
        half4 vt[8];
        tr_read8<0, 8 * VPITCH, 64, 8 * VPITCH + 64, 16 * VPITCH, 24 * VPITCH, 16 * VPITCH + 64, 24 * VPITCH + 64>(vb, vt);
#pragma unroll
        for (int s2 = 0; s2 < 2; ++s2) { half8 pf;
#pragma unroll
            for (int j = 0; j < 8; ++j) pf[j] = (f16)a[8 * s2 + j];
            O0 = mfma32(cat4(vt[4 * s2], vt[4 * s2 + 1]), pf, O0); O1 = mfma32(cat4(vt[4 * s2 + 2], vt[4 * s2 + 3]), pf, O1); }
        asm volatile("" ::: "memory");
        if (__all(carry >= 104.0f)) break;
    }
    if (!SAMPLE || r < 4) { f16* op = (f16*)(ws + WS_OAB) + (size_t)qrow * 1024 + 512 + h * 64 + 4 * h2;
#pragma unroll
        for (int gi = 0; gi < 4; ++gi) {
            *(u32x2*)(op + 8 * gi) = (u32x2){pkh(O0[4 * gi], O0[4 * gi + 1]), pkh(O0[4 * gi + 2], O0[4 * gi + 3])};
            *(u32x2*)(op + 32 + 8 * gi) = (u32x2){pkh(O1[4 * gi], O1[4 * gi + 1]), pkh(O1[4 * gi + 2], O1[4 * gi + 3])}; } }
}

#undef SB_LOAD_TILE
constexpr int NU_SIDX = DECB, NU_SSB = DECB, NU_PIDX = NB * (SEQ / 16), NU_PSB = NB * (SEQ / 32), NU_ALL = NU_SIDX + NU_SSB + NU_PIDX + NU_PSB;
__device__ __forceinline__ void p2_attention(const Frame& F, const Params& P, int qword = CW_QUEUE, int tmask = 127) {
    for (;;) {
        __syncthreads();
        if (F.tid == 0) F.MISC[16] = __hip_atomic_fetch_add(F.ctl + qword, 1u, RLX_AGENT);
        __syncthreads();
        int u = (int)F.MISC[16];
        if (u >= NU_ALL) break;
#ifndef NO_SIDX
        if (u < NU_SIDX) { if (tmask & 1) idx_unit<true>(F, P, u, 0, tmask >> 4); continue; }
#endif
        u -= NU_SIDX;
#ifndef NO_SSB
        if (u < NU_SSB) { if (tmask & 2) sb_item<true>(P, u, F.wave, 0, F.lds + F.wave * WBUF, F.lane); continue; }
#endif
        u -= NU_SSB;
#ifndef NO_PIDX
        if (u < NU_PIDX) { if (tmask & 4) idx_unit<false>(F, P, u & 3, SEQ / 16 - 1 - (u >> 2), tmask >> 4); continue; }
#endif
        u -= NU_PIDX;
#ifndef NO_PSB
        if (tmask & 8) sb_item<false>(P, u & 3, F.wave, SEQ / 32 - 1 - (u >> 2), F.lds + F.wave * WBUF, F.lane);
#endif
    }
}
__device__ __forceinline__ void p7_final(const Frame& F, const Params& P) {
    const float* SS = (const float*)(P.ws + WS_SS3);
    const int gw = F.bx * NWAVES + F.wave, NGW = F.G * NWAVES;
    for (int m = gw; m < MR; m += NGW) {
        const float rs = rstd_from_parts(SS, m);
        f32x4* yr = (f32x4*)(P.out + (m < MP ? O_Y_P + (size_t)m * DM : O_Y_S + (size_t)(m - MP) * DM)) + F.lane;
        const f32x4* gf = (const f32x4*)P.g_final + F.lane;
#pragma unroll
        for (int j = 0; j < 4; ++j) { const f32x4 v = yr[64 * j], g = gf[64 * j]; yr[64 * j] = (f32x4){v[0] * rs * g[0], v[1] * rs * g[1], v[2] * rs * g[2], v[3] * rs * g[3]}; }
    }
}

constexpr int N_PHASES = 8;
__global__ void __launch_bounds__(NWAVES * 64, 2) fwd(Params P) {
    extern __shared__ __attribute__((aligned(16))) unsigned char lds_raw[];
    Frame F;
    F.lds = (LAS unsigned char*)lds_raw;
    F.MISC = (volatile LAS unsigned*)(F.lds + MISC_OFF);
    F.tid = threadIdx.x; F.lane = F.tid & 63; F.wave = __builtin_amdgcn_readfirstlane(F.tid >> 6);
    F.G = gridDim.x; F.bx = blockIdx.x;
    F.ctl = (unsigned*)(P.ws + WS_CTL);
    if (F.tid < 64) F.MISC[F.tid] = 0u;
    __syncthreads();
    const bool multi = (P.ph_hi - P.ph_lo) > 1;
    XcdBarrier bar; bar.bar = F.ctl + CW_BAR; bar.x = 0; bar.st = nullptr;
    if (multi) bar = xcd_barrier_post(F.ctl + CW_BAR, F.MISC + 8);
    unsigned char* ws = P.ws;
    const int lo = P.ph_lo, hi = P.ph_hi;
#ifndef PHMASK
#define PHMASK 0xFF
#endif
#define IN(k) (((PHMASK >> (k)) & 1) && lo <= (k) && (k) < hi)
#define SEAM(k) do { if (IN(k) && IN((k) + 1)) xcd_barrier(bar); } while (0)

    if (IN(0)) { p0_prologue(F, P);
#ifdef PROBE_P0X2
        p0_prologue(F, P);
#endif
        SEAM(0); }
    if (IN(1)) {
        pg8::Gemm g{(const f16*)(ws + WS_XH), (const f16*)(ws + WS_WIN), DM, DM, DM}; pg8::StaticOrder S; S.init(MP, NIN, F.G, F.bx);
        EpiInProj E{(const float*)(ws + WS_RSTD1), (const f32x2*)(ws + WS_ROPE), P.out, ws};
        small_gemm_wg(F.lds, g, E, F.bx, F.G, (NIN / 256) * 32, 1, F.wave, F.lane);
        pg8::gemm_phase<EpiInProj, pg8::StaticOrder, true>(F.lds, g, S, E);
#if defined(PROBE_GX2) && ((PROBE_GX2 >> 1) & 1)
        __syncthreads(); pg8::gemm_phase<EpiInProj, pg8::StaticOrder, true>(F.lds, g, S, E);
#endif
        SEAM(1);
    }
    if (IN(2)) { p2_attention(F, P);
#ifdef PROBE_P2X2
        p2_attention(F, P, CW_QUEUE + 64, PROBE_P2X2);
#endif
        SEAM(2); }
    if (IN(3)) {
        pg8::Gemm g{(const f16*)(ws + WS_OAB), (const f16*)(ws + WS_WBR), DM, DM, 512}; pg8::PairOrder S; S.S.init(MP, DM, F.G, F.bx); S.K = 512;
        EpiBranch E{(const f16*)(ws + WS_G), (f16*)(ws + WS_MG)};
        small_gemm_wg(F.lds, g, E, F.bx, F.G, (DM / 256) * 32, 2, F.wave, F.lane);
        pg8::gemm_phase<EpiBranch, pg8::PairOrder, false>(F.lds, g, S, E);
#if defined(PROBE_GX2) && ((PROBE_GX2 >> 3) & 1)
        __syncthreads(); pg8::gemm_phase<EpiBranch, pg8::PairOrder, false>(F.lds, g, S, E);
#endif
        SEAM(3);
    }
    if (IN(4)) {
        pg8::Gemm g{(const f16*)(ws + WS_MG), (const f16*)(ws + WS_WO), DM, DM, DM}; pg8::StaticOrder S; S.init(MP, DM, F.G, F.bx);
        EpiWo E{P.x_p, P.x_s, (float*)(ws + WS_H), (f16*)(ws + WS_HH), (float*)(ws + WS_SS2)};
        small_gemm_wg(F.lds, g, E, F.bx, F.G, (DM / 256) * 32, 1, F.wave, F.lane);
        pg8::gemm_phase<EpiWo, pg8::StaticOrder, false>(F.lds, g, S, E);
#if defined(PROBE_GX2) && ((PROBE_GX2 >> 4) & 1)
        __syncthreads(); pg8::gemm_phase<EpiWo, pg8::StaticOrder, false>(F.lds, g, S, E);
#endif
        SEAM(4);
    }
    if (IN(5)) {
        pg8::Gemm g{(const f16*)(ws + WS_HH), (const f16*)(ws + WS_WGU), DM, DM, DM}; pg8::StaticOrder S; S.init(MP, NGU, F.G, F.bx);
        EpiGateUp E{(const float*)(ws + WS_SS2), (f16*)(ws + WS_ACT)};
        if (F.bx >= F.G / 2) small_gemm_wg(F.lds, g, E, F.bx - F.G / 2, F.G - F.G / 2, (NGU / 256) * 32, 1, F.wave, F.lane);
        pg8::gemm_phase<EpiGateUp, pg8::StaticOrder, true>(F.lds, g, S, E);
#if defined(PROBE_GX2) && ((PROBE_GX2 >> 5) & 1)
        __syncthreads(); pg8::gemm_phase<EpiGateUp, pg8::StaticOrder, true>(F.lds, g, S, E);
#endif
        SEAM(5);
    }
    if (IN(6)) {
        pg8::Gemm g{(const f16*)(ws + WS_ACT), (const f16*)(ws + WS_WDN), DFF, DFF, DFF}; pg8::StaticOrder S; S.init(MP, DM, F.G, F.bx);
        EpiDown E{(const float*)(ws + WS_H), P.out, (float*)(ws + WS_SS3)};
        small_gemm_wg(F.lds, g, E, F.bx, F.G, (DM / 256) * 32, 1, F.wave, F.lane);
        pg8::gemm_phase<EpiDown, pg8::StaticOrder, false>(F.lds, g, S, E);
#if defined(PROBE_GX2) && ((PROBE_GX2 >> 6) & 1)
        __syncthreads(); pg8::gemm_phase<EpiDown, pg8::StaticOrder, false>(F.lds, g, S, E);
#endif
        SEAM(6);
    }
    if (IN(7)) p7_final(F, P);
#undef IN
#undef SEAM
}

#ifndef MK_N_LAUNCHES
#define MK_N_LAUNCHES 1
#endif
extern "C" void kernel_launch(void* const* d_in, const int* in_sizes, int n_in, void* d_out, int out_size, void* d_ws, size_t ws_size, hipStream_t stream) {
    static int grid = 0;
    if (grid == 0) {
        if (n_in != 16 || out_size != (int)O_END || ws_size < WS_END) { fprintf(stderr, "kernel_launch: unexpected sizes (n_in %d, out %d, ws %zu, need %zu)\n", n_in, out_size, ws_size, (size_t)WS_END); grid = -1; return; }
        int dev = 0, cus = 0, per_cu = 0;
        if (hipGetDevice(&dev) != hipSuccess || hipDeviceGetAttribute(&cus, hipDeviceAttributeMultiprocessorCount, dev) != hipSuccess) { grid = -1; return; }
        if (hipFuncSetAttribute((const void*)fwd, hipFuncAttributeMaxDynamicSharedMemorySize, LDS_BYTES) != hipSuccess) { fprintf(stderr, "kernel_launch: hipFuncSetAttribute failed\n"); grid = -1; return; }
        if (hipOccupancyMaxActiveBlocksPerMultiprocessor(&per_cu, (const void*)fwd, NWAVES * 64, LDS_BYTES) != hipSuccess || per_cu < 1) { fprintf(stderr, "kernel_launch: occupancy query says %d\n", per_cu); }
        (void)hipGetLastError();
        grid = cus;
    }
    if (grid < 0) return;
    (void)hipMemsetAsync((char*)d_ws + WS_CTL, 0, CTL_ZERO_BYTES, stream);
    Params p{};
    p.x_p = (const float*)d_in[0]; p.x_s = (const float*)d_in[1]; p.c_kva = (const float*)d_in[2]; p.c_ki = (const float*)d_in[3]; p.c_kvb = (const float*)d_in[4]; p.pt = (const int*)d_in[5];
    p.w_in = (const float*)d_in[6]; p.w_bra = (const float*)d_in[7]; p.w_brb = (const float*)d_in[8]; p.w_o = (const float*)d_in[9]; p.g_attn = (const float*)d_in[10]; p.g_ffn = (const float*)d_in[11];
    p.w_gate = (const float*)d_in[12]; p.w_up = (const float*)d_in[13]; p.w_down = (const float*)d_in[14]; p.g_final = (const float*)d_in[15];
    p.out = (float*)d_out; p.ws = (unsigned char*)d_ws;
#if MK_N_LAUNCHES == 1
    p.ph_lo = 0; p.ph_hi = N_PHASES;
    hipLaunchKernelGGL(fwd, dim3(grid), dim3(NWAVES * 64), LDS_BYTES, stream, p);
#else
    for (int k = 0; k < N_PHASES; ++k) { p.ph_lo = k; p.ph_hi = k + 1; hipLaunchKernelGGL(fwd, dim3(grid), dim3(NWAVES * 64), LDS_BYTES, stream, p); }
#endif
}
```

Baseline: 1.217 ms.

## Split prompt DSA into indexer phase plus dense masked attention phase

```diff
diff --git a/kernel.hip b/kernel.hip
--- a/kernel.hip
+++ b/kernel.hip
@@ -153,11 +153,13 @@
 constexpr size_t WS_VB = WS_KB + al((size_t)MT * 512 * 2);
 constexpr size_t WS_G = WS_VB + al((size_t)MT * 512 * 2);
 constexpr size_t WS_OAB = WS_G + al((size_t)MT * 2048 * 2);
-constexpr size_t WS_MG = WS_OAB + al((size_t)MT * DM * 2);
-constexpr size_t WS_H = WS_MG + al((size_t)MT * DM * 2);
-constexpr size_t WS_HH = WS_H + al((size_t)MT * DM * 4);
-constexpr size_t WS_ACT = WS_HH + al((size_t)MT * DM * 2);
-constexpr size_t WS_END = WS_ACT + al((size_t)MT * DFF * 2);
+constexpr size_t WS_MG = WS_XH;
+constexpr size_t WS_H = WS_G;
+constexpr size_t WS_HH = WS_OAB;
+constexpr size_t WS_ACT = WS_QA;
+static_assert(WS_ACT + (size_t)MT * DFF * 2 <= WS_G && (size_t)MT * DM * 4 <= (size_t)MT * 2048 * 2, "overlays fit");
+constexpr size_t WS_MASK = WS_OAB + al((size_t)MT * DM * 2);
+constexpr size_t WS_END = WS_MASK + al((size_t)MP * 512);
 constexpr int CW_QUEUE = 64;
 constexpr int CW_BAR = 4096;
 
@@ -531,9 +533,11 @@
     for (int e = 3; e >= 0; --e) { const unsigned ce = c[e]; if (!found && cum + ce >= need) { b = 4 * lane + e; a = cum; found = true; } cum += ce; }
     bin = __shfl(b, L); above = __shfl(a, L);
 }
-__device__ __forceinline__ int topk_select(LAS const unsigned short* row, int n, LAS unsigned* hist, LAS unsigned short* idxo, int lane) {
+template <bool MASKOUT> __device__ __forceinline__ int topk_select(LAS const unsigned short* row, int n, LAS unsigned* hist, LAS unsigned short* idxo, unsigned char* maskb, int lane) {
     LAUNDER(lane);
-    if (n <= TOPK) { for (int i = lane; i < n; i += 64) idxo[i] = (unsigned short)i; LDS_WAIT(); return n; }
+    if (n <= TOPK) {
+        if (MASKOUT) { const int rem = n - 8 * lane; maskb[lane] = (unsigned char)(rem >= 8 ? 0xFFu : (rem > 0 ? (1u << rem) - 1u : 0u)); return n; }
+        for (int i = lane; i < n; i += 64) idxo[i] = (unsigned short)i; LDS_WAIT(); return n; }
     unsigned B1 = 0, ab1 = 0, B2 = 0, ab2 = 0;
     find_bin(hist, (unsigned)TOPK, lane, B1, ab1);
     LDS_WAIT(); asm volatile("" ::: "memory");
@@ -543,8 +547,8 @@
     for (int base = 0; base < n; base += 512) { const int i0 = base + 8 * lane;
         if (i0 < n) { const u32x4 v = *(LAS const u32x4*)(row + i0);
 #pragma unroll
-            for (int e = 0; e < 8; ++e) { const unsigned k = tokey((v[e >> 1] >> (16 * (e & 1))) & 0xFFFFu);
-                if ((i0 + e < n) && (k >> 8) == B1) __hip_atomic_fetch_add(hist + (k & 255u), 1u, __ATOMIC_RELAXED, __HIP_MEMORY_SCOPE_WORKGROUP); } } }
+            for (int e = 0; e < 8; ++e) { const unsigned k = (v[e >> 1] >> (16 * (e & 1))) & 0xFFFFu;
+                if ((k >> 8) == B1) __hip_atomic_fetch_add(hist + (k & 255u), 1u, __ATOMIC_RELAXED, __HIP_MEMORY_SCOPE_WORKGROUP); } } }
     LDS_WAIT(); asm volatile("" ::: "memory");
     find_bin(hist, (unsigned)TOPK - ab1, lane, B2, ab2);
     LDS_WAIT(); asm volatile("" ::: "memory");
@@ -557,18 +561,19 @@
         u32x4 v = (u32x4){0u, 0u, 0u, 0u}; if (i0 < n) v = *(LAS const u32x4*)(row + i0);
         unsigned gtm = 0, eqm = 0;
 #pragma unroll
-        for (int e = 0; e < 8; ++e) { const unsigned k = tokey((v[e >> 1] >> (16 * (e & 1))) & 0xFFFFu); const bool in = i0 + e < n; gtm |= (in && k > T) ? (1u << e) : 0u; eqm |= (in && k == T) ? (1u << e) : 0u; }
+        for (int e = 0; e < 8; ++e) { const unsigned k = (v[e >> 1] >> (16 * (e & 1))) & 0xFFFFu; gtm |= (k > T) ? (1u << e) : 0u; eqm |= (k == T) ? (1u << e) : 0u; }
         unsigned selm = gtm;
         if (__ballot(eqm != 0u)) { unsigned ex, tot; const unsigned ce = (unsigned)__popc(eqm); WPREFIX(ce, ex, tot);
             unsigned tb = ties + ex;
 #pragma unroll
             for (int e = 0; e < 8; ++e) if ((eqm >> e) & 1u) { if (tb < r2) selm |= 1u << e; ++tb; }
             ties += tot; }
-        unsigned ex, tot; const unsigned cs = (unsigned)__popc(selm); WPREFIX(cs, ex, tot);
-        int p = pos + (int)ex;
-#pragma unroll
-        for (int e = 0; e < 8; ++e) if ((selm >> e) & 1u) { idxo[p] = (unsigned short)(i0 + e); ++p; }
-        pos += (int)tot; }
+        if (MASKOUT) { maskb[i0 >> 3] = (unsigned char)selm; }
+        else { unsigned ex, tot; const unsigned cs = (unsigned)__popc(selm); WPREFIX(cs, ex, tot);
+            int p = pos + (int)ex;
+#pragma unroll
+            for (int e = 0; e < 8; ++e) if ((selm >> e) & 1u) { idxo[p] = (unsigned short)(i0 + e); ++p; }
+            pos += (int)tot; } }
 #undef WPREFIX
     LDS_WAIT();
     return pos;
@@ -591,7 +596,7 @@
         a = *(const f32x4*)p; b = *(const f32x4*)(p + 4); }
     __device__ __forceinline__ half8 get() const { return cvt8(a, b); }
 };
-template <bool SAMPLE> __device__ __forceinline__ void dsa_pair(const KvSrc& S, LAS const unsigned short* idx, int cnt, const f16* QA, int qrow, int c, LAS unsigned char* vbuf, f16* OAB, int lane) {
+template <bool SAMPLE> __device__ __forceinline__ void dsa_pair(const KvSrc& S, LAS const unsigned short* idx, int cnt, const f16* QA, int qrow, int c, LAS unsigned char* vbuf, f16* OAB, int lane, bool fake = false) {
     LAUNDER(lane);
     const int fr = lane & 15, fq = lane >> 4;
     half8 B0, B1;
@@ -604,7 +609,7 @@
     for (int gb = 0; gb < 16; gb += GBK) {
         KvFrag<SAMPLE> A[GBK][2];
 #pragma unroll
-        for (int j = 0; j < GBK; ++j) { const int slot = 16 * (gb + j) + fr, key = idx[slot < cnt ? slot : cnt - 1];
+        for (int j = 0; j < GBK; ++j) { const int slot = 16 * (gb + j) + fr, key = fake ? (slot & 15) : idx[slot < cnt ? slot : cnt - 1];
             A[j][0].load(S, key, 0, c * 64 + 8 * fq); A[j][1].load(S, key, 0, c * 64 + 32 + 8 * fq); }
 #pragma unroll
         for (int j = 0; j < GBK; ++j) { s[gb + j] = mfma16(A[j][0].get(), B0, (f32x4){0.f, 0.f, 0.f, 0.f}); s[gb + j] = mfma16(A[j][1].get(), B1, s[gb + j]); }
@@ -615,7 +620,7 @@
 #pragma unroll
         for (int ch = 0; ch < 4; ++ch)
 #pragma unroll
-            for (int i = 0; i < 8; ++i) { const int slot = 64 * ch + (lane >> 3) + 8 * i, key = idx[slot < cnt ? slot : cnt - 1]; Vr[ch % NVB][i].load(S, key, 1, c * 64 + 8 * (lane & 7)); }
+            for (int i = 0; i < 8; ++i) { const int slot = 64 * ch + (lane >> 3) + 8 * i, key = fake ? (slot & 15) : idx[slot < cnt ? slot : cnt - 1]; Vr[ch % NVB][i].load(S, key, 1, c * 64 + 8 * (lane & 7)); }
         asm volatile("" ::: "memory");
     }
     float mx = -INFINITY;
@@ -657,7 +662,7 @@
         }
         asm volatile("" ::: "memory");
     }
-    if (fr < 4) { const float il = 1.0f / l; f16* op = OAB + (size_t)qrow * 1024 + (4 * c + fr) * 64 + 4 * fq;
+    if (fr < 4 && !fake) { const float il = 1.0f / l; f16* op = OAB + (size_t)qrow * 1024 + (4 * c + fr) * 64 + 4 * fq;
 #pragma unroll
         for (int dt = 0; dt < 4; ++dt) *(u32x2*)(op + 16 * dt) = (u32x2){pkh(o[dt][0] * il, o[dt][1] * il), pkh(o[dt][2] * il, o[dt][3] * il)}; }
 }
@@ -671,42 +676,69 @@
     const int qrow_l = SAMPLE ? rowbase + (fr < 4 ? fr : 3) : rowbase + t0 + fr;
     constexpr int SCP = SAMPLE ? SCP_S : SCP_P;
     for (int i = F.tid; i < 16 * HIST_PITCH / 4; i += NWAVES * 64) ((LAS unsigned*)(F.lds + HIST_OFF))[i] = 0u;
+    if (!SAMPLE) {
+        const int nk = 16 * (tt + 1), ne = ((nk + 511) & ~511) - nk;
+        for (int i = F.tid; i < 16 * (ne / 8); i += NWAVES * 64) { const int q = i / (ne / 8), c8 = i % (ne / 8); *(LAS u32x4*)(F.lds + q * SCP + (nk + 8 * c8) * 2) = (u32x4){0u, 0u, 0u, 0u}; }
+    }
     LDS_WAIT(); __syncthreads();
     {
-        half8 Bq[8][2]; float w[8];
-#pragma unroll
-        for (int h = 0; h < 8; ++h) { const f16* q = QI + (size_t)qrow_l * 512 + h * 64; Bq[h][0] = *(const half8*)(q + 8 * fq); Bq[h][1] = *(const half8*)(q + 32 + 8 * fq); w[h] = WI[(size_t)qrow_l * 8 + h] * 0.125f; }
+        half8 Bq[8][2], Qh[2], Ql[2]; float w[8];
+        {   float qt[2][8];
+#pragma unroll
+            for (int i = 0; i < 8; ++i) { qt[0][i] = 0.f; qt[1][i] = 0.f; }
+#pragma unroll
+            for (int h = 0; h < 8; ++h) { const f16* q = QI + (size_t)qrow_l * 512 + h * 64; Bq[h][0] = *(const half8*)(q + 8 * fq); Bq[h][1] = *(const half8*)(q + 32 + 8 * fq); w[h] = WI[(size_t)qrow_l * 8 + h] * 0.0625f;
+#pragma unroll
+                for (int i = 0; i < 8; ++i) { qt[0][i] = fmaf(w[h], (float)Bq[h][0][i], qt[0][i]); qt[1][i] = fmaf(w[h], (float)Bq[h][1][i], qt[1][i]); } }
+#pragma unroll
+            for (int ks = 0; ks < 2; ++ks)
+#pragma unroll
+                for (int i = 0; i < 8; ++i) { const f16 hi = (f16)qt[ks][i]; Qh[ks][i] = hi; Ql[ks][i] = (f16)(qt[ks][i] - (float)hi); } }
         const int ng = SAMPLE ? (PAST / 16 + 1) : tt + 1, nit = (ng + 4 * NWAVES - 1) / (4 * NWAVES);
         const int* pt = P.pt + bs * NPAGES;
         const float* newki = P.out + O_KI_S + (size_t)bs * (DECS * 64);
-#pragma unroll 1
-        for (int it = 0; it < nit; ++it) {
-            const int g0 = 4 * (wave + NWAVES * it);
-            half8 Ah[4][2]; f32x4 Af[4][4];
-#pragma unroll
-            for (int j = 0; j < 4; ++j) { const int g = (g0 + j < ng) ? g0 + j : ng - 1;
-                if (SAMPLE) { const int key = 16 * g + fr, kc = key < PAST ? key : PAST - 1, kn = key - PAST;
-                    const float* p = (key < PAST ? P.c_ki + ((size_t)pt[kc >> 7] * PAGE + (kc & (PAGE - 1))) * 64 : newki + (kn < DECS ? kn : DECS - 1) * 64) + 8 * fq;
-                    Af[j][0] = *(const f32x4*)p; Af[j][1] = *(const f32x4*)(p + 4); Af[j][2] = *(const f32x4*)(p + 32); Af[j][3] = *(const f32x4*)(p + 36); }
-                else { const f16* k = KI + (size_t)(rowbase + 16 * g + fr) * 64 + 8 * fq; Ah[j][0] = *(const half8*)k; Ah[j][1] = *(const half8*)(k + 32); } }
-#pragma unroll
-            for (int j = 0; j < 4; ++j) {
-                const half8 A0 = SAMPLE ? cvt8(Af[j][0], Af[j][1]) : Ah[j][0], A1 = SAMPLE ? cvt8(Af[j][2], Af[j][3]) : Ah[j][1];
-                f32x4 sc = (f32x4){0.f, 0.f, 0.f, 0.f};
-#pragma unroll
-                for (int h = 0; h < 8; ++h) { f32x4 sv = mfma16(A0, Bq[h][0], (f32x4){0.f, 0.f, 0.f, 0.f}); sv = mfma16(A1, Bq[h][1], sv);
-#pragma unroll
-                    for (int e = 0; e < 4; ++e) sc[e] = fmaf(w[h], fmaxf(sv[e], 0.f), sc[e]); }
-                if (g0 + j < ng && (!SAMPLE || fr < 4)) { const unsigned w0 = pkh(sc[0], sc[1]), w1 = pkh(sc[2], sc[3]);
-                    *(LAS u32x2*)(F.lds + fr * SCP + (16 * (g0 + j) + 4 * fq) * 2) = (u32x2){w0, w1};
-                    const int kb = 16 * (g0 + j) + 4 * fq, qp = SAMPLE ? PAST + fr : t0 + fr;
-                    LAS unsigned* hq = (LAS unsigned*)(F.lds + HIST_OFF + fr * HIST_PITCH);
-                    if (kb + 0 <= qp) __hip_atomic_fetch_add(hq + (tokey(w0 & 0xFFFFu) >> 8), 1u, __ATOMIC_RELAXED, __HIP_MEMORY_SCOPE_WORKGROUP);
-                    if (kb + 1 <= qp) __hip_atomic_fetch_add(hq + (tokey(w0 >> 16) >> 8), 1u, __ATOMIC_RELAXED, __HIP_MEMORY_SCOPE_WORKGROUP);
-                    if (kb + 2 <= qp) __hip_atomic_fetch_add(hq + (tokey(w1 & 0xFFFFu) >> 8), 1u, __ATOMIC_RELAXED, __HIP_MEMORY_SCOPE_WORKGROUP);
-                    if (kb + 3 <= qp) __hip_atomic_fetch_add(hq + (tokey(w1 >> 16) >> 8), 1u, __ATOMIC_RELAXED, __HIP_MEMORY_SCOPE_WORKGROUP); }
+        const int qp = SAMPLE ? PAST + fr : t0 + fr;
+        LAS unsigned* hq = (LAS unsigned*)(F.lds + HIST_OFF + fr * HIST_PITCH);
+        half8 Ah[2][4][2]; f32x4 Af[1][4][4];
+#define IDX_LOAD(SET, IT) do { const int g0_ = 4 * (wave + NWAVES * (IT)); _Pragma("unroll") for (int j = 0; j < 4; ++j) { const int g = (g0_ + j < ng) ? g0_ + j : ng - 1; \
+            if (SAMPLE) { const int key = 16 * g + fr, kc = key < PAST ? key : PAST - 1, kn = key - PAST; \
+                const float* p_ = (key < PAST ? P.c_ki + ((size_t)pt[kc >> 7] * PAGE + (kc & (PAGE - 1))) * 64 : newki + (kn < DECS ? kn : DECS - 1) * 64) + 8 * fq; \
+                Af[SET][j][0] = *(const f32x4*)p_; Af[SET][j][1] = *(const f32x4*)(p_ + 4); Af[SET][j][2] = *(const f32x4*)(p_ + 32); Af[SET][j][3] = *(const f32x4*)(p_ + 36); } \
+            else { const f16* k_ = KI + (size_t)(rowbase + 16 * g + fr) * 64 + 8 * fq; Ah[SET][j][0] = *(const half8*)k_; Ah[SET][j][1] = *(const half8*)(k_ + 32); } } } while (0)
+#define IDX_COMPUTE(SET, IT) do { const int g0_ = 4 * (wave + NWAVES * (IT)); _Pragma("unroll") for (int j = 0; j < 4; ++j) { \
+            const half8 A0 = SAMPLE ? cvt8(Af[SET][j][0], Af[SET][j][1]) : Ah[SET][j][0], A1 = SAMPLE ? cvt8(Af[SET][j][2], Af[SET][j][3]) : Ah[SET][j][1]; \
+            f32x4 sc = mfma16(A0, Qh[0], (f32x4){0.f, 0.f, 0.f, 0.f}); sc = mfma16(A1, Qh[1], sc); sc = mfma16(A0, Ql[0], sc); sc = mfma16(A1, Ql[1], sc); \
+            f32x4 sv[8]; \
+            _Pragma("unroll") for (int h = 0; h < 8; ++h) sv[h] = mfma16(A0, Bq[h][0], (f32x4){0.f, 0.f, 0.f, 0.f}); \
+            _Pragma("unroll") for (int h = 0; h < 8; ++h) sv[h] = mfma16(A1, Bq[h][1], sv[h]); \
+            _Pragma("unroll") for (int h = 0; h < 8; ++h) { _Pragma("unroll") for (int e = 0; e < 4; ++e) sc[e] = fmaf(w[h], __builtin_fabsf(sv[h][e]), sc[e]); } \
+            const int g = g0_ + j; \
+            if (g < ng && (!SAMPLE || fr < 4)) { unsigned w0 = pkh(sc[0], sc[1]), w1 = pkh(sc[2], sc[3]); \
+                w0 ^= (((w0 & 0x80008000u) >> 15) * 0x7FFFu) | 0x80008000u; w1 ^= (((w1 & 0x80008000u) >> 15) * 0x7FFFu) | 0x80008000u;     \
+                const int kb = 16 * g + 4 * fq; \
+                if (g < ng - 1) { \
+                    __hip_atomic_fetch_add(hq + ((w0 >> 8) & 255u), 1u, __ATOMIC_RELAXED, __HIP_MEMORY_SCOPE_WORKGROUP); __hip_atomic_fetch_add(hq + (w0 >> 24), 1u, __ATOMIC_RELAXED, __HIP_MEMORY_SCOPE_WORKGROUP); \
+                    __hip_atomic_fetch_add(hq + ((w1 >> 8) & 255u), 1u, __ATOMIC_RELAXED, __HIP_MEMORY_SCOPE_WORKGROUP); __hip_atomic_fetch_add(hq + (w1 >> 24), 1u, __ATOMIC_RELAXED, __HIP_MEMORY_SCOPE_WORKGROUP); \
+                } else {              \
+                    if (kb + 0 <= qp) __hip_atomic_fetch_add(hq + ((w0 >> 8) & 255u), 1u, __ATOMIC_RELAXED, __HIP_MEMORY_SCOPE_WORKGROUP); else w0 &= 0xFFFF0000u; \
+                    if (kb + 1 <= qp) __hip_atomic_fetch_add(hq + (w0 >> 24), 1u, __ATOMIC_RELAXED, __HIP_MEMORY_SCOPE_WORKGROUP); else w0 &= 0x0000FFFFu; \
+                    if (kb + 2 <= qp) __hip_atomic_fetch_add(hq + ((w1 >> 8) & 255u), 1u, __ATOMIC_RELAXED, __HIP_MEMORY_SCOPE_WORKGROUP); else w1 &= 0xFFFF0000u; \
+                    if (kb + 3 <= qp) __hip_atomic_fetch_add(hq + (w1 >> 24), 1u, __ATOMIC_RELAXED, __HIP_MEMORY_SCOPE_WORKGROUP); else w1 &= 0x0000FFFFu; } \
+                *(LAS u32x2*)(F.lds + fr * SCP + kb * 2) = (u32x2){w0, w1}; } } } while (0)
+        if (SAMPLE) {
+#pragma unroll 1
+            for (int it = 0; it < nit; ++it) { IDX_LOAD(0, it); IDX_COMPUTE(0, it); }
+        } else {
+            IDX_LOAD(0, 0);
+#pragma unroll 1
+            for (int it = 0; it < nit; it += 2) {
+                if (it + 1 < nit) IDX_LOAD(1, it + 1);
+                IDX_COMPUTE(0, it);
+                if (it + 1 < nit) { if (it + 2 < nit) IDX_LOAD(0, it + 2); IDX_COMPUTE(1, it + 1); }
             }
         }
+#undef IDX_LOAD
+#undef IDX_COMPUTE
     }
     LDS_WAIT(); __syncthreads();
     if (!(smask & 2)) return;
@@ -714,17 +746,18 @@
     for (int qi = wave; qi < (SAMPLE ? 4 : 16); qi += NWAVES) {
         LAS unsigned short* io = (LAS unsigned short*)(F.lds + IDXL_OFF + qi * IDXL_PITCH);
         const int n = SAMPLE ? PAST + qi + 1 : t0 + qi + 1;
-        const int cnt = topk_select((LAS const unsigned short*)(F.lds + qi * SCP), n, (LAS unsigned*)(F.lds + HIST_OFF + qi * HIST_PITCH), io, lane);
+        const int cnt = topk_select<!SAMPLE>((LAS const unsigned short*)(F.lds + qi * SCP), n, (LAS unsigned*)(F.lds + HIST_OFF + qi * HIST_PITCH), io, ws + WS_MASK + (size_t)(rowbase + t0 + qi) * 512, lane);
         if (lane == 0) io[256] = (unsigned short)cnt;
     }
+    if (!SAMPLE) return;
     LDS_WAIT(); __syncthreads();
     if (!(smask & 4)) return;
     KvSrc S; S.KA = (const f16*)(ws + WS_KA); S.VA = (const f16*)(ws + WS_VA); S.cache = P.c_kva; S.newrows = P.out + O_KVA_S + (size_t)bs * (DECS * 256); S.pt = P.pt + bs * NPAGES; S.rowbase = rowbase;
 #pragma unroll 1
-    for (int p = wave; p < (SAMPLE ? 8 : 32); p += NWAVES) { const int qi = p >> 1, c = p & 1;
+    for (int p = wave; p < 8; p += NWAVES) { const int qi = p >> 1, c = p & 1;
         LAS const unsigned short* io = (LAS const unsigned short*)(F.lds + IDXL_OFF + qi * IDXL_PITCH);
         const int cnt = io[256];
-        dsa_pair<SAMPLE>(S, io, cnt, (const f16*)(ws + WS_QA), rowbase + t0 + qi, c, F.lds + wave * WBUF, (f16*)(ws + WS_OAB), lane);
+        dsa_pair<true>(S, io, cnt, (const f16*)(ws + WS_QA), rowbase + t0 + qi, c, F.lds + wave * WBUF, (f16*)(ws + WS_OAB), lane, (smask & 8) != 0);
     }
 }
 
@@ -809,29 +842,97 @@
 }
 
 #undef SB_LOAD_TILE
-constexpr int NU_SIDX = DECB, NU_SSB = DECB, NU_PIDX = NB * (SEQ / 16), NU_PSB = NB * (SEQ / 32), NU_ALL = NU_SIDX + NU_SSB + NU_PIDX + NU_PSB;
-__device__ __forceinline__ void p2_attention(const Frame& F, const Params& P, int qword = CW_QUEUE, int tmask = 127) {
+constexpr int DK_TILE = 64 * VPITCH;
+__device__ __forceinline__ void dsa_dense_unit(const Frame& F, const Params& P, int b, int qt, int c) {
+    unsigned char* ws = P.ws;
+    int lane = F.lane; LAUNDER(lane);
+    const int wave = F.wave, r = lane & 31, h2 = lane >> 5, tid = F.tid;
+    const f16* KA = (const f16*)(ws + WS_KA); const f16* VA = (const f16*)(ws + WS_VA);
+    const int qrow = b * SEQ + 64 * qt + 8 * wave + (r >> 2), head = 4 * c + (r & 3);
+    half8 Bq[4];
+#pragma unroll
+    for (int ks = 0; ks < 4; ++ks) Bq[ks] = *(const half8*)((const f16*)(ws + WS_QA) + (size_t)qrow * 512 + head * 64 + 16 * ks + 8 * h2);
+    const unsigned* mrow = (const unsigned*)(ws + WS_MASK) + (size_t)qrow * 128;
+    f32x16 O0, O1;
+#pragma unroll
+    for (int i = 0; i < 16; ++i) { O0[i] = 0.f; O1[i] = 0.f; }
+    float l = 0.f, m = -1.0e30f;
+    const int nkt = qt + 1;
+    LAS unsigned char* kt0 = F.lds;
+    const int lrow = tid >> 3, lpc = tid & 7;
+    const size_t gsrc = (size_t)(b * SEQ + lrow) * 128 + c * 64 + 8 * lpc;
+    LAS unsigned char* ldst = F.lds + lrow * VPITCH + lpc * 16;
+    half8 kreg = *(const half8*)(KA + gsrc), vreg = *(const half8*)(VA + gsrc);
+    *(LAS half8*)ldst = kreg; *(LAS half8*)(ldst + 2 * DK_TILE) = vreg;
+    unsigned mw0 = mrow[0], mw1 = mrow[1];
+    const unsigned vb0 = lds_addr_of(F.lds + 2 * DK_TILE) + (unsigned)((4 * h2 + ((lane & 15) >> 2)) * VPITCH + (16 * ((lane >> 4) & 1) + 4 * (lane & 3)) * 2);
+#pragma unroll 1
+    for (int kt = 0; kt < nkt; ++kt) {
+        const int buf = kt & 1;
+        unsigned nw0 = 0, nw1 = 0;
+        if (kt + 1 < nkt) { kreg = *(const half8*)(KA + gsrc + (size_t)(64 * (kt + 1)) * 128); vreg = *(const half8*)(VA + gsrc + (size_t)(64 * (kt + 1)) * 128); nw0 = mrow[2 * kt + 2]; nw1 = mrow[2 * kt + 3]; }
+        LDS_WAIT(); __syncthreads();
+        f32x16 s0, s1;
+#pragma unroll
+        for (int i = 0; i < 16; ++i) { s0[i] = 0.f; s1[i] = 0.f; }
+        { const LAS unsigned char* kb = kt0 + buf * DK_TILE + r * VPITCH + 16 * h2;
+#pragma unroll
+          for (int ks = 0; ks < 4; ++ks) s0 = mfma32(*(const LAS half8*)(kb + 32 * ks), Bq[ks], s0);
+#pragma unroll
+          for (int ks = 0; ks < 4; ++ks) s1 = mfma32(*(const LAS half8*)(kb + 32 * VPITCH + 32 * ks), Bq[ks], s1); }
+        half4 vt0[8], vt1[8];
+        { const unsigned vb = vb0 + (unsigned)(buf * DK_TILE);
+          tr_read8<0, 8 * VPITCH, 64, 8 * VPITCH + 64, 16 * VPITCH, 24 * VPITCH, 16 * VPITCH + 64, 24 * VPITCH + 64>(vb, vt0);
+          tr_read8<32 * VPITCH, 40 * VPITCH, 32 * VPITCH + 64, 40 * VPITCH + 64, 48 * VPITCH, 56 * VPITCH, 48 * VPITCH + 64, 56 * VPITCH + 64>(vb, vt1); }
+#define DD_HALF(S_, W_, VT_) do { \
+            float smax = fmaxf(fmaxf(S_[0], S_[1]), fmaxf(S_[2], S_[3])); \
+            _Pragma("unroll") for (int i = 4; i < 16; i += 4) smax = fmaxf(smax, fmaxf(fmaxf(S_[i], S_[i + 1]), fmaxf(S_[i + 2], S_[i + 3]))); \
+            smax *= (0.125f * LOG2E); smax = fmaxf(smax, __shfl_xor(smax, 32));        \
+            if (__any(smax > m + 10.0f)) { const float mn = smax > m + 10.0f ? smax : m, al_ = __builtin_amdgcn_exp2f(m - mn); \
+                _Pragma("unroll") for (int i = 0; i < 16; ++i) { O0[i] *= al_; O1[i] *= al_; } \
+                l *= al_; m = mn; } \
+            const int w_ = (int)((W_) >> (4 * h2)); float a[16]; \
+            _Pragma("unroll") for (int i = 0; i < 16; ++i) { const float p_ = __builtin_amdgcn_exp2f(fmaf(S_[i], 0.125f * LOG2E, -m)); \
+                a[i] = __uint_as_float(__float_as_uint(p_) & (unsigned)__builtin_amdgcn_sbfe(w_, (i & 3) + 8 * (i >> 2), 1)); l += a[i]; } \
+            _Pragma("unroll") for (int s2 = 0; s2 < 2; ++s2) { half8 pf; \
+                _Pragma("unroll") for (int j = 0; j < 8; ++j) pf[j] = (f16)a[8 * s2 + j]; \
+                O0 = mfma32(cat4(VT_[4 * s2], VT_[4 * s2 + 1]), pf, O0); O1 = mfma32(cat4(VT_[4 * s2 + 2], VT_[4 * s2 + 3]), pf, O1); } } while (0)
+        DD_HALF(s0, mw0, vt0);
+        DD_HALF(s1, mw1, vt1);
+#undef DD_HALF
+        if (kt + 1 < nkt) { LAS unsigned char* d = ldst + (buf ^ 1) * DK_TILE; *(LAS half8*)d = kreg; *(LAS half8*)(d + 2 * DK_TILE) = vreg; mw0 = nw0; mw1 = nw1; }
+    }
+    l += __shfl_xor(l, 32);
+    const float il = 1.0f / l;
+    f16* op = (f16*)(ws + WS_OAB) + (size_t)qrow * 1024 + head * 64 + 4 * h2;
+#pragma unroll
+    for (int gi = 0; gi < 4; ++gi) {
+        *(u32x2*)(op + 8 * gi) = (u32x2){pkh(O0[4 * gi] * il, O0[4 * gi + 1] * il), pkh(O0[4 * gi + 2] * il, O0[4 * gi + 3] * il)};
+        *(u32x2*)(op + 32 + 8 * gi) = (u32x2){pkh(O1[4 * gi] * il, O1[4 * gi + 1] * il), pkh(O1[4 * gi + 2] * il, O1[4 * gi + 3] * il)}; }
+}
+
+constexpr int NU_SAMPLE = 2 * DECB, NU_PB_IDX = SEQ / 16, NU_PB_DSA = 2 * (SEQ / 64), NU_PB_SB = SEQ / 32;
+template <int PART> __device__ __forceinline__ void p2_attention(const Frame& F, const Params& P, int qword, int tmask = 127) {
+    const int hb = (int)(xb_xcc_id() & 3u);
+    constexpr int NPB = PART == 0 ? NU_PB_IDX : NU_PB_DSA + NU_PB_SB;
+    unsigned dead = PART == 0 ? 0u : 16u;
     for (;;) {
         __syncthreads();
-        if (F.tid == 0) F.MISC[16] = __hip_atomic_fetch_add(F.ctl + qword, 1u, RLX_AGENT);
+        if (F.tid == 0) { int u = -1;
+            if (!(dead & 16u)) { const unsigned t = __hip_atomic_fetch_add(F.ctl + qword + 64 * 4, 1u, RLX_AGENT); if (t < (unsigned)NU_SAMPLE) u = (int)t; else dead |= 16u; }
+            for (int k = 0; k < NB && u < 0; ++k) { const int b = (hb + k) & 3;
+                if (!(dead & (1u << b))) { const unsigned t = __hip_atomic_fetch_add(F.ctl + qword + 64 * b, 1u, RLX_AGENT); if (t < (unsigned)NPB) u = NU_SAMPLE + b * NPB + (int)t; else dead |= 1u << b; } }
+            F.MISC[16] = (unsigned)u; }
         __syncthreads();
         int u = (int)F.MISC[16];
-        if (u >= NU_ALL) break;
-#ifndef NO_SIDX
-        if (u < NU_SIDX) { if (tmask & 1) idx_unit<true>(F, P, u, 0, tmask >> 4); continue; }
-#endif
-        u -= NU_SIDX;
-#ifndef NO_SSB
-        if (u < NU_SSB) { if (tmask & 2) sb_item<true>(P, u, F.wave, 0, F.lds + F.wave * WBUF, F.lane); continue; }
-#endif
-        u -= NU_SSB;
-#ifndef NO_PIDX
-        if (u < NU_PIDX) { if (tmask & 4) idx_unit<false>(F, P, u & 3, SEQ / 16 - 1 - (u >> 2), tmask >> 4); continue; }
-#endif
-        u -= NU_PIDX;
-#ifndef NO_PSB
-        if (tmask & 8) sb_item<false>(P, u & 3, F.wave, SEQ / 32 - 1 - (u >> 2), F.lds + F.wave * WBUF, F.lane);
-#endif
+        if (u < 0) break;
+        if (u < DECB) { if (tmask & 1) idx_unit<true>(F, P, u, 0, tmask >> 4); continue; }
+        if (u < NU_SAMPLE) { if (tmask & 2) sb_item<true>(P, u - DECB, F.wave, 0, F.lds + F.wave * WBUF, F.lane); continue; }
+        u -= NU_SAMPLE;
+        const int b = u / NPB, t = u % NPB;
+        if (PART == 0) { if (tmask & 4) idx_unit<false>(F, P, b, NU_PB_IDX - 1 - t, tmask >> 4); continue; }
+        if (t < NU_PB_DSA) { if (tmask & 4) dsa_dense_unit(F, P, b, SEQ / 64 - 1 - (t >> 1), t & 1); continue; }
+        if (tmask & 8) sb_item<false>(P, b, F.wave, SEQ / 32 - 1 - (t - NU_PB_DSA), F.lds + F.wave * WBUF, F.lane);
     }
 }
 __device__ __forceinline__ void p7_final(const Frame& F, const Params& P) {
@@ -846,7 +947,7 @@
     }
 }
 
-constexpr int N_PHASES = 8;
+constexpr int N_PHASES = 9;
 __global__ void __launch_bounds__(NWAVES * 64, 2) fwd(Params P) {
     extern __shared__ __attribute__((aligned(16))) unsigned char lds_raw[];
     Frame F;
@@ -863,7 +964,7 @@
     unsigned char* ws = P.ws;
     const int lo = P.ph_lo, hi = P.ph_hi;
 #ifndef PHMASK
-#define PHMASK 0xFF
+#define PHMASK 0x1FF
 #endif
 #define IN(k) (((PHMASK >> (k)) & 1) && lo <= (k) && (k) < hi)
 #define SEAM(k) do { if (IN(k) && IN((k) + 1)) xcd_barrier(bar); } while (0)
@@ -883,52 +984,57 @@
 #endif
         SEAM(1);
     }
-    if (IN(2)) { p2_attention(F, P);
-#ifdef PROBE_P2X2
-        p2_attention(F, P, CW_QUEUE + 64, PROBE_P2X2);
+    if (IN(2)) { p2_attention<0>(F, P, CW_QUEUE);
+#ifdef PROBE_P2A
+        p2_attention<0>(F, P, CW_QUEUE + 64 * 16, PROBE_P2A);
 #endif
         SEAM(2); }
-    if (IN(3)) {
+    if (IN(3)) { p2_attention<1>(F, P, CW_QUEUE + 64 * 8);
+#ifdef PROBE_P2B
+        p2_attention<1>(F, P, CW_QUEUE + 64 * 24, PROBE_P2B);
+#endif
+        SEAM(3); }
+    if (IN(4)) {
         pg8::Gemm g{(const f16*)(ws + WS_OAB), (const f16*)(ws + WS_WBR), DM, DM, 512}; pg8::PairOrder S; S.S.init(MP, DM, F.G, F.bx); S.K = 512;
         EpiBranch E{(const f16*)(ws + WS_G), (f16*)(ws + WS_MG)};
         small_gemm_wg(F.lds, g, E, F.bx, F.G, (DM / 256) * 32, 2, F.wave, F.lane);
         pg8::gemm_phase<EpiBranch, pg8::PairOrder, false>(F.lds, g, S, E);
-#if defined(PROBE_GX2) && ((PROBE_GX2 >> 3) & 1)
+#if defined(PROBE_GX2) && ((PROBE_GX2 >> 4) & 1)
         __syncthreads(); pg8::gemm_phase<EpiBranch, pg8::PairOrder, false>(F.lds, g, S, E);
 #endif
-        SEAM(3);
-    }
-    if (IN(4)) {
+        SEAM(4);
+    }
+    if (IN(5)) {
         pg8::Gemm g{(const f16*)(ws + WS_MG), (const f16*)(ws + WS_WO), DM, DM, DM}; pg8::StaticOrder S; S.init(MP, DM, F.G, F.bx);
         EpiWo E{P.x_p, P.x_s, (float*)(ws + WS_H), (f16*)(ws + WS_HH), (float*)(ws + WS_SS2)};
         small_gemm_wg(F.lds, g, E, F.bx, F.G, (DM / 256) * 32, 1, F.wave, F.lane);
         pg8::gemm_phase<EpiWo, pg8::StaticOrder, false>(F.lds, g, S, E);
-#if defined(PROBE_GX2) && ((PROBE_GX2 >> 4) & 1)
+#if defined(PROBE_GX2) && ((PROBE_GX2 >> 5) & 1)
         __syncthreads(); pg8::gemm_phase<EpiWo, pg8::StaticOrder, false>(F.lds, g, S, E);
 #endif
-        SEAM(4);
-    }
-    if (IN(5)) {
+        SEAM(5);
+    }
+    if (IN(6)) {
         pg8::Gemm g{(const f16*)(ws + WS_HH), (const f16*)(ws + WS_WGU), DM, DM, DM}; pg8::StaticOrder S; S.init(MP, NGU, F.G, F.bx);
         EpiGateUp E{(const float*)(ws + WS_SS2), (f16*)(ws + WS_ACT)};
         if (F.bx >= F.G / 2) small_gemm_wg(F.lds, g, E, F.bx - F.G / 2, F.G - F.G / 2, (NGU / 256) * 32, 1, F.wave, F.lane);
         pg8::gemm_phase<EpiGateUp, pg8::StaticOrder, true>(F.lds, g, S, E);
-#if defined(PROBE_GX2) && ((PROBE_GX2 >> 5) & 1)
+#if defined(PROBE_GX2) && ((PROBE_GX2 >> 6) & 1)
         __syncthreads(); pg8::gemm_phase<EpiGateUp, pg8::StaticOrder, true>(F.lds, g, S, E);
 #endif
-        SEAM(5);
-    }
-    if (IN(6)) {
+        SEAM(6);
+    }
+    if (IN(7)) {
         pg8::Gemm g{(const f16*)(ws + WS_ACT), (const f16*)(ws + WS_WDN), DFF, DFF, DFF}; pg8::StaticOrder S; S.init(MP, DM, F.G, F.bx);
         EpiDown E{(const float*)(ws + WS_H), P.out, (float*)(ws + WS_SS3)};
         small_gemm_wg(F.lds, g, E, F.bx, F.G, (DM / 256) * 32, 1, F.wave, F.lane);
         pg8::gemm_phase<EpiDown, pg8::StaticOrder, false>(F.lds, g, S, E);
-#if defined(PROBE_GX2) && ((PROBE_GX2 >> 6) & 1)
+#if defined(PROBE_GX2) && ((PROBE_GX2 >> 7) & 1)
         __syncthreads(); pg8::gemm_phase<EpiDown, pg8::StaticOrder, false>(F.lds, g, S, E);
 #endif
-        SEAM(6);
-    }
-    if (IN(7)) p7_final(F, P);
+        SEAM(7);
+    }
+    if (IN(8)) p7_final(F, P);
 #undef IN
 #undef SEAM
 }
```

Result: faster. 1.175 ms (-3.4%).
